# Kernel optimization log

Hardware: AMD Instinct MI355X
Metric: run time of the kernel (lower is better)

The kernel has to match this reference:

```python
"""Hybrid bidirectional encoder trunk: DEPTH interleaved layers applied to two request groups with shared weights.

Layer i: token mixer (i mod 2) -> cross-attention into memory tokens -> SwiGLU FFN.
Each sub-layer uses sandwich RMSNorm: x <- x + post_norm(sublayer(pre_norm(x))).
  mixer 0 (A): multi-scale centred average pooling minus identity, per-group linear map, per-channel scale.
  mixer 1 (B): gMLP spatial gating over 128-position chunks, one 128x128 matrix per head group (bidirectional, unmasked).
Inputs : x_prompt (BATCH, SEQ, D_MODEL), x_sample (DEC_BATCH, DEC_SEQ, D_MODEL),
         mem_prompt (BATCH, N_MEM, D_MODEL), mem_sample (DEC_BATCH, N_MEM, D_MODEL), weights.
Outputs: (y_prompt (BATCH, SEQ, D_MODEL), y_sample (DEC_BATCH, DEC_SEQ, D_MODEL)).
"""
import math
import jax, jax.numpy as jnp
from jax import lax

D_MODEL = 2048
BATCH = 4
SEQ = 2048
DEPTH = 4
DEC_BATCH = 8
DEC_SEQ = 2048

N_MIXERS = 2
N_POOL_LAYERS = (DEPTH + 1) // 2
N_GMLP_LAYERS = DEPTH // 2
POOL_WINDOWS = (2, 4, 8, 16)
N_POOL_GROUPS = len(POOL_WINDOWS)
POOL_GROUP_DIM = D_MODEL // N_POOL_GROUPS
CHUNK = 128
D_GATE = D_MODEL
N_SG_HEADS = 8
SG_HEAD_DIM = D_GATE // N_SG_HEADS
N_MEM = 256
N_XHEADS = 4
XHEAD_DIM = D_MODEL // N_XHEADS
D_FF = int(math.ceil((8 * D_MODEL / 3) / 256) * 256)
N_NORMS = 6
EPS = 1e-6


def rmsnorm(x, g):
    xf = x.astype(jnp.float32)
    r = xf * lax.rsqrt(jnp.mean(xf * xf, axis=-1, keepdims=True) + EPS)
    return (r * g.astype(jnp.float32)).astype(x.dtype)


def layernorm(x, g, b):
    xf = x.astype(jnp.float32)
    mu = jnp.mean(xf, axis=-1, keepdims=True)
    xc = xf - mu
    var = jnp.mean(xc * xc, axis=-1, keepdims=True)
    y = xc * lax.rsqrt(var + EPS) * g.astype(jnp.float32) + b.astype(jnp.float32)
    return y.astype(x.dtype)


def pool_mixer(x, w_group, scale):
    """x: (B,S,D). Group g averages over a centred window of POOL_WINDOWS[g] positions
    [t - w/2, t + w/2 - 1] (padding excluded), minus the token itself."""
    B, S, D = x.shape
    xf = x.astype(jnp.float32)
    c = jnp.concatenate([jnp.zeros((B, 1, D), jnp.float32), jnp.cumsum(xf, axis=1)], axis=1)
    c = c.reshape(B, S + 1, N_POOL_GROUPS, POOL_GROUP_DIM)
    t = jnp.arange(S, dtype=jnp.int32)[:, None]
    half = jnp.array(POOL_WINDOWS, dtype=jnp.int32)[None, :] // 2
    lo = jnp.clip(t - half, 0, S)
    hi = jnp.clip(t + half, 0, S)
    gidx = jnp.arange(N_POOL_GROUPS, dtype=jnp.int32)[None, :]
    win_sum = c[:, hi, gidx, :] - c[:, lo, gidx, :]
    count = (hi - lo).astype(jnp.float32)[None, :, :, None]
    diff = win_sum / count - xf.reshape(B, S, N_POOL_GROUPS, POOL_GROUP_DIM)
    y = jnp.einsum('bsgc,gcd->bsgd', diff.astype(x.dtype), w_group)
    return y.reshape(B, S, D) * scale


def gmlp_mixer(x, w_in, ln_g, ln_b, w_s, b_s, w_out):
    """Chunked spatial gating: u * (W_s v + b) within each 128-position chunk."""
    B, S, D = x.shape
    h = jax.nn.gelu(x @ w_in)
    u, v = h[..., :D_GATE], h[..., D_GATE:]
    v = layernorm(v, ln_g, ln_b)
    v = v.reshape(B, S // CHUNK, CHUNK, N_SG_HEADS, SG_HEAD_DIM)
    mixed = jnp.einsum('hpq,bnqhc->bnphc', w_s, v) + b_s.T[None, None, :, :, None]
    gated = u * mixed.reshape(B, S, D_GATE)
    return gated @ w_out


def cross_attention(x, mem, wq, wk, wv, wo):
    B, S, D = x.shape
    M = mem.shape[1]
    q = (x @ wq).reshape(B, S, N_XHEADS, XHEAD_DIM)
    k = (mem @ wk).reshape(B, M, N_XHEADS, XHEAD_DIM)
    v = (mem @ wv).reshape(B, M, N_XHEADS, XHEAD_DIM)
    s = jnp.einsum('bshd,bmhd->bhsm', q, k).astype(jnp.float32) * (XHEAD_DIM ** -0.5)
    p = jax.nn.softmax(s, axis=-1).astype(x.dtype)
    o = jnp.einsum('bhsm,bmhd->bshd', p, v).reshape(B, S, D)
    return o @ wo


def swiglu(x, w_gate, w_up, w_down):
    return (jax.nn.silu(x @ w_gate) * (x @ w_up)) @ w_down


def trunk(x, mem, norm_gains, mem_norm, pool_w, pool_scale, gmlp_w_in, gmlp_ln_g, gmlp_ln_b,
          gmlp_w_s, gmlp_b_s, gmlp_w_out, attn_wq, attn_wk, attn_wv, attn_wo,
          ffn_w_gate, ffn_w_up, ffn_w_down):
    for i in range(DEPTH):
        g = norm_gains[i]
        j = i // N_MIXERS
        h = rmsnorm(x, g[0])
        if i % N_MIXERS == 0:
            h = pool_mixer(h, pool_w[j], pool_scale[j])
        else:
            h = gmlp_mixer(h, gmlp_w_in[j], gmlp_ln_g[j], gmlp_ln_b[j], gmlp_w_s[j],
                           gmlp_b_s[j], gmlp_w_out[j])
        x = x + rmsnorm(h, g[1])
        memn = rmsnorm(mem, mem_norm[i])
        h = cross_attention(rmsnorm(x, g[2]), memn, attn_wq[i], attn_wk[i], attn_wv[i], attn_wo[i])
        x = x + rmsnorm(h, g[3])
        h = swiglu(rmsnorm(x, g[4]), ffn_w_gate[i], ffn_w_up[i], ffn_w_down[i])
        x = x + rmsnorm(h, g[5])
    return x


def setup_inputs(seed: int = 0) -> dict:
    key = jax.random.key(seed)
    ks = jax.random.split(key, 24)
    f32 = jnp.float32

    def nrm(k, shape, scale):
        return jax.random.normal(k, shape, f32) * scale

    return {
        "x_prompt": nrm(ks[0], (BATCH, SEQ, D_MODEL), 1.0),
        "x_sample": nrm(ks[1], (DEC_BATCH, DEC_SEQ, D_MODEL), 1.0),
        "mem_prompt": nrm(ks[2], (BATCH, N_MEM, D_MODEL), 1.0),
        "mem_sample": nrm(ks[3], (DEC_BATCH, N_MEM, D_MODEL), 1.0),
        "norm_gains": 1.0 + nrm(ks[4], (DEPTH, N_NORMS, D_MODEL), 0.05),
        "mem_norm": 1.0 + nrm(ks[5], (DEPTH, D_MODEL), 0.05),
        "pool_w": nrm(ks[6], (N_POOL_LAYERS, N_POOL_GROUPS, POOL_GROUP_DIM, POOL_GROUP_DIM), POOL_GROUP_DIM ** -0.5),
        "pool_scale": 1.0 + nrm(ks[7], (N_POOL_LAYERS, D_MODEL), 0.1),
        "gmlp_w_in": nrm(ks[8], (N_GMLP_LAYERS, D_MODEL, 2 * D_GATE), D_MODEL ** -0.5),
        "gmlp_ln_g": 1.0 + nrm(ks[9], (N_GMLP_LAYERS, D_GATE), 0.05),
        "gmlp_ln_b": nrm(ks[10], (N_GMLP_LAYERS, D_GATE), 0.02),
        "gmlp_w_s": nrm(ks[11], (N_GMLP_LAYERS, N_SG_HEADS, CHUNK, CHUNK), 0.5 * CHUNK ** -0.5),
        "gmlp_b_s": 1.0 + nrm(ks[12], (N_GMLP_LAYERS, N_SG_HEADS, CHUNK), 0.1),
        "gmlp_w_out": nrm(ks[13], (N_GMLP_LAYERS, D_GATE, D_MODEL), D_GATE ** -0.5),
        "attn_wq": nrm(ks[14], (DEPTH, D_MODEL, D_MODEL), D_MODEL ** -0.5),
        "attn_wk": nrm(ks[15], (DEPTH, D_MODEL, D_MODEL), D_MODEL ** -0.5),
        "attn_wv": nrm(ks[16], (DEPTH, D_MODEL, D_MODEL), D_MODEL ** -0.5),
        "attn_wo": nrm(ks[17], (DEPTH, D_MODEL, D_MODEL), D_MODEL ** -0.5),
        "ffn_w_gate": nrm(ks[18], (DEPTH, D_MODEL, D_FF), D_MODEL ** -0.5),
        "ffn_w_up": nrm(ks[19], (DEPTH, D_MODEL, D_FF), D_MODEL ** -0.5),
        "ffn_w_down": nrm(ks[20], (DEPTH, D_FF, D_MODEL), D_FF ** -0.5),
    }


def reference(x_prompt, x_sample, mem_prompt, mem_sample, norm_gains, mem_norm, pool_w, pool_scale,
              gmlp_w_in, gmlp_ln_g, gmlp_ln_b, gmlp_w_s, gmlp_b_s, gmlp_w_out,
              attn_wq, attn_wk, attn_wv, attn_wo, ffn_w_gate, ffn_w_up, ffn_w_down):
    y_prompt = trunk(x_prompt, mem_prompt, norm_gains, mem_norm, pool_w, pool_scale, gmlp_w_in,
                     gmlp_ln_g, gmlp_ln_b, gmlp_w_s, gmlp_b_s, gmlp_w_out, attn_wq, attn_wk,
                     attn_wv, attn_wo, ffn_w_gate, ffn_w_up, ffn_w_down)
    y_sample = trunk(x_sample, mem_sample, norm_gains, mem_norm, pool_w, pool_scale, gmlp_w_in,
                     gmlp_ln_g, gmlp_ln_b, gmlp_w_s, gmlp_b_s, gmlp_w_out, attn_wq, attn_wk,
                     attn_wv, attn_wo, ffn_w_gate, ffn_w_up, ffn_w_down)
    return (y_prompt, y_sample)
```

## Files before the change

kernel.hip:

```cpp
#include <hip/hip_runtime.h>
#include <cstdio>
#include <cstdint>

namespace mk {
#define LAS __attribute__((address_space(3)))
#define GAS __attribute__((address_space(1)))
typedef unsigned short bf16_t;
typedef short bf16x8 __attribute__((ext_vector_type(8)));
typedef float f32x4 __attribute__((ext_vector_type(4)));
typedef float f32x2 __attribute__((ext_vector_type(2)));
typedef unsigned u32x4 __attribute__((ext_vector_type(4)));
typedef unsigned u32x2 __attribute__((ext_vector_type(2)));

constexpr int D = 2048, SEQ = 2048, NB = 12, M = NB * SEQ, DEPTH = 4, NMEM = 256, MM = NB * NMEM, DFF = 5632, NH = 4, HD = 512, DG = 2048;
constexpr int NPROMPT_ROWS = 4 * SEQ, NPROMPT_MEM = 4 * NMEM;
constexpr float EPS = 1e-6f;
constexpr int NWAVES = 8, NTHREADS = 512, GRID = 256;
#ifndef PHASES
#define PHASES 0xFFFFF
#endif
#define PH(b) ((PHASES >> (b)) & 1)

constexpr size_t MiB = 1u << 20;
constexpr size_t WS_CTL = 0, CTL_BYTES = 1 * MiB;
constexpr size_t WS_WPOOL = 1 * MiB;
constexpr size_t WS_WS = WS_WPOOL + 4 * MiB;
constexpr size_t WS_WIN = WS_WS + 1 * MiB;
constexpr size_t WS_WOUT = WS_WIN + 32 * MiB;
constexpr size_t WS_WQ = WS_WOUT + 16 * MiB;
constexpr size_t WS_WK = WS_WQ + 32 * MiB;
constexpr size_t WS_WV = WS_WK + 32 * MiB;
constexpr size_t WS_WO = WS_WV + 32 * MiB;
constexpr size_t WS_WGU = WS_WO + 32 * MiB;
constexpr size_t WS_WDN = WS_WGU + 176 * MiB;
constexpr size_t WS_MEMBN = WS_WDN + 88 * MiB;
constexpr size_t WS_KMAT = WS_MEMBN + 12 * MiB;
constexpr size_t WS_VT = WS_KMAT + 48 * MiB;
constexpr size_t WS_XB = WS_VT + 48 * MiB;
constexpr size_t WS_HB = WS_XB + 96 * MiB;
constexpr size_t WS_BIG = WS_HB + 96 * MiB;
constexpr size_t WS_SSP = WS_BIG + 264 * MiB;
constexpr size_t WS_VST = WS_SSP + 3 * MiB;
constexpr size_t WS_RSP = WS_VST + 6 * MiB;
constexpr size_t WS_END = WS_RSP + 2 * MiB;
constexpr size_t BIG_U = 0, BIG_V = 96 * MiB, BIG_DA = 0, BIG_Q = 0, BIG_O = 96 * MiB, BIG_PT = 192 * MiB, BIG_HF = 0;
constexpr int CW_BAR = 4096;

constexpr int RING_BYTES = 131072, RED_OFF = RING_BYTES, RED_BYTES = 4096, MISC_OFF = RED_OFF + RED_BYTES, LDS_BYTES = 147456;

#define LDS_WAIT() asm volatile("s_waitcnt lgkmcnt(0)" ::: "memory")
#define VM_WAIT() asm volatile("s_waitcnt vmcnt(0)" ::: "memory")

#define XB_TMO      128
#define XB_XCNT(j)  (256  + 64 * (j))
#define XB_XSUB(j)  (1280 + 64 * (j))
#define XB_XGEN(j)  (2304 + 64 * (j))
#define XB_TOP      3328
#define XB_TOPGEN   3392
#define XCD_BAR_WORDS 3456
#define XB_SPIN_CAP (1u << 18)
__device__ __forceinline__ unsigned xb_ld(unsigned* p)              { return __hip_atomic_load(p, __ATOMIC_RELAXED, __HIP_MEMORY_SCOPE_AGENT); }
__device__ __forceinline__ unsigned xb_add(unsigned* p, unsigned v) { return __hip_atomic_fetch_add(p, v, __ATOMIC_RELAXED, __HIP_MEMORY_SCOPE_AGENT); }
__device__ __forceinline__ unsigned xb_xcc_id() { return (unsigned)__builtin_amdgcn_s_getreg((3 << 11) | 20) & 0xFu; }
#define XB_SPIN(cond, bar) do { unsigned _sp = 0; while (cond) { __builtin_amdgcn_s_sleep(1); \
    if ((++_sp & 255u) == 0u) { if (xb_ld(&(bar)[XB_TMO])) break; if (_sp > XB_SPIN_CAP) { atomicAdd(&(bar)[XB_TMO], 1u); break; } } } } while (0)
struct XcdBarrier { unsigned* bar; unsigned x; volatile LAS unsigned* st; };
__device__ __forceinline__ XcdBarrier xcd_barrier_post(unsigned* bar, volatile LAS unsigned* st) {
    XcdBarrier b; b.bar = bar; b.x = xb_xcc_id(); b.st = st;
    if (threadIdx.x == 0) (void)xb_add(&bar[XB_XCNT(b.x)], 1u);
    return b;
}
__device__ __forceinline__ void xcd_barrier_complete(unsigned* bar, unsigned x, unsigned& nloc, unsigned& nx) {
    const unsigned G = gridDim.x * gridDim.y * gridDim.z;
    unsigned sum, cnt, mine, sp = 0u;
    for (;;) {
        sum = 0u; cnt = 0u; mine = 0u;
#pragma unroll
        for (unsigned j = 0; j < 16; ++j) { const unsigned c = xb_ld(&bar[XB_XCNT(j)]); sum += c; cnt += (c > 0u) ? 1u : 0u; mine = (j == x) ? c : mine; }
        if (sum == G) break;
        __builtin_amdgcn_s_sleep(1);
        if ((++sp & 255u) == 0u) { if (xb_ld(&bar[XB_TMO])) break; if (sp > XB_SPIN_CAP) { atomicAdd(&bar[XB_TMO], 1u); break; } }
    }
    nloc = mine > 0u ? mine : 1u; nx = cnt > 0u ? cnt : 1u;
}
__device__ __forceinline__ void xcd_barrier(const XcdBarrier& b) {
    asm volatile("s_waitcnt vmcnt(0)" ::: "memory");
    __syncthreads();
    if (threadIdx.x == 0) {
        unsigned* bar = b.bar;
        __builtin_amdgcn_s_waitcnt(0);
        unsigned nloc = b.st[0], nx = b.st[1];
        if (nloc == 0u) { xcd_barrier_complete(bar, b.x, nloc, nx); b.st[0] = nloc; b.st[1] = nx; }
        const unsigned old = xb_add(&bar[XB_XSUB(b.x)], 1u);
        const unsigned gen = old / nloc;
        if (old + 1u == (gen + 1u) * nloc) {
            __builtin_amdgcn_fence(__ATOMIC_RELEASE, "agent");
            asm volatile("s_waitcnt vmcnt(0)" ::: "memory");
            const unsigned og = xb_add(&bar[XB_TOP], 1u);
            const unsigned tg = og / nx;
            if (og + 1u == (tg + 1u) * nx) xb_add(&bar[XB_TOPGEN], 1u);
            else XB_SPIN(xb_ld(&bar[XB_TOPGEN]) == tg, bar);
            __builtin_amdgcn_fence(__ATOMIC_ACQUIRE, "agent");
            xb_add(&bar[XB_XGEN(b.x)], 1u);
            asm volatile("s_waitcnt vmcnt(0)" ::: "memory");
        } else {
            XB_SPIN(xb_ld(&bar[XB_XGEN(b.x)]) == gen, bar);
            __builtin_amdgcn_fence(__ATOMIC_ACQUIRE, "agent");
            asm volatile("s_waitcnt vmcnt(0)" ::: "memory");
        }
    }
    __syncthreads();
}

__device__ __forceinline__ unsigned cvt_pk_bf16(float lo, float hi) { unsigned r; asm volatile("v_cvt_pk_bf16_f32 %0, %1, %2" : "=v"(r) : "v"(lo), "v"(hi)); return r; }
__device__ __forceinline__ float bf_lo(unsigned w) { return __uint_as_float(w << 16); }
__device__ __forceinline__ float bf_hi(unsigned w) { return __uint_as_float(w & 0xffff0000u); }
__device__ __forceinline__ float wave_sum(float v) {
#pragma unroll
    for (int o = 1; o < 64; o <<= 1) v += __shfl_xor(v, o);
    return v;
}
__device__ __forceinline__ float fast_exp(float x) { return __builtin_amdgcn_exp2f(x * 1.4426950408889634f); }
__device__ __forceinline__ float gelu_tanh_f(float x) {
    const float u = x * (1.5957691216057308f + 0.07135481282803448f * x * x);
    return x * __builtin_amdgcn_rcpf(1.f + fast_exp(-u));
}
__device__ __forceinline__ float silu_f(float x) { return x * __builtin_amdgcn_rcpf(1.f + fast_exp(-x)); }

constexpr int BM = 256, BK = 64, HALF = 128, HTB = HALF * BK * 2, NXCD = 8, WGM = 8;
__device__ __forceinline__ int lds_byte(int r, int c) { const int st = (r >> 4) * 2 + (c >> 5), rr = r & 15, cc = c & 31, ob = rr * 64 + cc * 2; return st * 1024 + (ob ^ (((ob >> 9) & 1) << 5)); }
__device__ __forceinline__ void stage_rc(int b, int& R, int& C) { const int st = b / 1024, sb = b % 1024, swz = sb ^ (((sb >> 9) & 1) << 5); R = (st >> 1) * 16 + swz / 64; C = (st & 1) * 32 + (swz % 64) / 2; }
__device__ __forceinline__ int perm32(int rho) { const int n = rho >> 4, i = rho & 15; return 8 * (i >> 2) + 4 * n + (i & 3); }

struct GU { const char* A; const char* B; int r0, c0, aux; };
struct Tile { int pm, pn; };
template <int nM, int nN> struct Order {
    static constexpr int nwg = nM * nN, G = GRID;
    __device__ __forceinline__ bool tile(int i, Tile& t) const {
        int c = (int)blockIdx.x; asm volatile("" : "+s"(c));
        const long L = (long)i * G + c; if (L >= nwg) return false;
        int wgid = (int)L; { const int q = nwg / NXCD, r = nwg % NXCD, xcd = wgid % NXCD, off = wgid / NXCD; wgid = (xcd < r ? xcd * (q + 1) : r * (q + 1) + (xcd - r) * q) + off; }
        const int nig = WGM * nN, gid = wgid / nig, fm = gid * WGM, gsz = (nM - fm) < WGM ? (nM - fm) : WGM;
        t.pm = fm + ((wgid % nig) % gsz); t.pn = (wgid % nig) / gsz; return true;
    }
};
template <class Epi, class Map, bool ALIGN_EPI>
__device__ __forceinline__ void gemm_phase(LAS unsigned char* lds, const Map& S, const Epi& E, const int K, const int lda, const int ldb) {
    int tid_ = threadIdx.x; asm volatile("" : "+v"(tid_));
    const int tid = tid_, wid = __builtin_amdgcn_readfirstlane(tid >> 6), lane = tid & 63, wr = wid >> 2, wc = wid & 3, fr = lane & 15, fq = lane >> 4;
    const int nt = K / BK;
    unsigned voffA[2], voffB[2];
#pragma unroll
    for (int i = 0; i < 2; ++i) { int R, C; stage_rc(tid * 16 + i * 8192, R, C); const int Rb = (R & ~31) + perm32(R & 31);
        voffA[i] = (unsigned)(R * lda + C) * 2u; voffB[i] = (unsigned)(Rb * ldb + C) * 2u; }
    const size_t kstep = (size_t)(BK * 2);
    const size_t hstepA = (size_t)HALF * lda * 2, hstepB = (size_t)HALF * ldb * 2;
    const unsigned ldsw = (unsigned)wid * 1024u;
    const int aoff = lds_byte(wr * 64 + fr, fq * 8), boff = lds_byte(wc * 32 + fr, fq * 8);
#define PG8_SA(b, h) (((b) * 2 + (h)) * HTB)
#define PG8_SB(b, h) ((4 + (b) * 2 + (h)) * HTB)
#define PG8_STAGE(bufoff, gbase, voff) do { _Pragma("unroll") for (int _i = 0; _i < 2; ++_i) \
        __builtin_amdgcn_global_load_lds((const unsigned*)((const char*)(gbase) + (voff)[_i]), (LAS unsigned*)(lds + (bufoff) + ldsw + _i * 8192), 16, 0, 0); } while (0)
#define PG8_LDA(dst, b, h) do { _Pragma("unroll") for (int m = 0; m < 4; ++m) _Pragma("unroll") for (int k = 0; k < 2; ++k) dst[m][k] = *(const LAS bf16x8*)(lds + PG8_SA(b, h) + aoff + m * 2048 + k * 1024); } while (0)
#define PG8_LDB(dst, b, h) do { _Pragma("unroll") for (int n = 0; n < 2; ++n) _Pragma("unroll") for (int k = 0; k < 2; ++k) dst[n][k] = *(const LAS bf16x8*)(lds + PG8_SB(b, h) + boff + n * 2048 + k * 1024); } while (0)
#define PG8_MMA(ai, bj, At, Bt) do { __builtin_amdgcn_s_setprio(1); _Pragma("unroll") for (int m = 0; m < 4; ++m) _Pragma("unroll") for (int n = 0; n < 2; ++n) _Pragma("unroll") for (int k = 0; k < 2; ++k) \
        acc[ai][bj][m][n] = __builtin_amdgcn_mfma_f32_16x16x32_bf16(Bt[n][k], At[m][k], acc[ai][bj][m][n], 0, 0, 0); __builtin_amdgcn_s_setprio(0); } while (0)
#define PG8_WAIT_V(n) asm volatile("s_waitcnt vmcnt(" #n ")" ::: "memory")
#define PG8_WAIT_L(n) asm volatile("s_waitcnt lgkmcnt(" #n ")" ::: "memory")
#define PG8_BAR __builtin_amdgcn_s_barrier()
#define PG8_SCHED __builtin_amdgcn_sched_barrier(0)
    GU cur, nxt; int ui = 0;
    if (!S.next(0, cur)) return;
    f32x4 acc[2][2][4][2];
#pragma unroll
    for (int a = 0; a < 2; ++a)
#pragma unroll
        for (int b = 0; b < 2; ++b)
#pragma unroll
            for (int m = 0; m < 4; ++m)
#pragma unroll
                for (int n = 0; n < 2; ++n) acc[a][b][m][n] = (f32x4){0.f, 0.f, 0.f, 0.f};
    bf16x8 At[4][2], B0[2][2], B1[2][2];
    const char* cA = cur.A; const char* cB = cur.B;
    PG8_STAGE(PG8_SB(0, 0), cB, voffB); PG8_STAGE(PG8_SB(0, 1), cB + hstepB, voffB); PG8_STAGE(PG8_SA(0, 0), cA, voffA); PG8_STAGE(PG8_SA(0, 1), cA + hstepA, voffA);
    if (wr == 1) PG8_BAR;
    PG8_WAIT_V(2); PG8_BAR;
    PG8_STAGE(PG8_SB(1, 0), cB + kstep, voffB); PG8_STAGE(PG8_SA(1, 0), cA + kstep, voffA); PG8_STAGE(PG8_SB(1, 1), cB + hstepB + kstep, voffB);
    PG8_WAIT_V(6); PG8_BAR;
    for (;;) {
        const bool has_next = S.next(ui + 1, nxt);
        const char* nA = has_next ? nxt.A : cA; const char* nB = has_next ? nxt.B : cB;
        for (int t = 0; t < nt; t += 2) {
            const bool last = (t == nt - 2);
            const char* a1 = cA + (size_t)(t + 1) * kstep;
            const char* a2 = last ? nA : cA + (size_t)(t + 2) * kstep; const char* b2 = last ? nB : cB + (size_t)(t + 2) * kstep;
            const char* a3 = a2 + kstep; const char* b3 = b2 + kstep;
            PG8_LDB(B0, 0, 0); PG8_LDB(B1, 0, 1); PG8_SCHED; PG8_LDA(At, 0, 0); PG8_STAGE(PG8_SA(1, 1), a1 + hstepA, voffA);
            PG8_WAIT_V(8); PG8_WAIT_L(0); PG8_BAR; PG8_MMA(0, 0, At, B0); PG8_MMA(0, 1, At, B1); PG8_BAR; PG8_SCHED;
            PG8_LDA(At, 0, 1); PG8_STAGE(PG8_SB(0, 0), b2, voffB); PG8_STAGE(PG8_SB(0, 1), b2 + hstepB, voffB); PG8_STAGE(PG8_SA(0, 0), a2, voffA);
            PG8_WAIT_V(8); PG8_WAIT_L(0); PG8_BAR; PG8_MMA(1, 0, At, B0); PG8_MMA(1, 1, At, B1); PG8_BAR; PG8_SCHED;
            PG8_LDB(B0, 1, 0); PG8_LDB(B1, 1, 1); PG8_SCHED; PG8_LDA(At, 1, 0); PG8_STAGE(PG8_SA(0, 1), a2 + hstepA, voffA);
            PG8_WAIT_V(8); PG8_WAIT_L(0); PG8_BAR; PG8_MMA(0, 0, At, B0); PG8_MMA(0, 1, At, B1); PG8_BAR; PG8_SCHED;
            PG8_LDA(At, 1, 1); PG8_STAGE(PG8_SB(1, 0), b3, voffB); PG8_STAGE(PG8_SB(1, 1), b3 + hstepB, voffB); PG8_STAGE(PG8_SA(1, 0), a3, voffA);
            PG8_WAIT_V(8); PG8_WAIT_L(0); PG8_BAR; PG8_MMA(1, 0, At, B0); PG8_MMA(1, 1, At, B1); PG8_BAR; PG8_SCHED;
        }
        if constexpr (ALIGN_EPI) { if (wr == 0) PG8_BAR; }
        E(acc, cur, wr, wc, fr, fq, lds);
        if (!has_next) break;
#pragma unroll
        for (int a = 0; a < 2; ++a)
#pragma unroll
            for (int b = 0; b < 2; ++b)
#pragma unroll
                for (int m = 0; m < 4; ++m)
#pragma unroll
                    for (int n = 0; n < 2; ++n) acc[a][b][m][n] = (f32x4){0.f, 0.f, 0.f, 0.f};
        cur = nxt; cA = nA; cB = nB; ++ui;
        if constexpr (ALIGN_EPI) { if (wr == 1) PG8_BAR; }
    }
    PG8_WAIT_V(0);
    if constexpr (!ALIGN_EPI) { if (wr == 0) PG8_BAR; }
    PG8_BAR;
#undef PG8_SA
#undef PG8_SB
#undef PG8_STAGE
#undef PG8_LDA
#undef PG8_LDB
#undef PG8_MMA
#undef PG8_WAIT_V
#undef PG8_WAIT_L
#undef PG8_BAR
#undef PG8_SCHED
}

template <int nM, int nN, int c0mul> struct MapReg {
    Order<nM, nN> o; const char* A; const char* B; size_t astep, bstep;
    __device__ __forceinline__ bool next(int i, GU& u) const { Tile t; if (!o.tile(i, t)) return false;
        u.A = A + (size_t)t.pm * astep; u.B = B + (size_t)t.pn * bstep; u.r0 = t.pm * BM; u.c0 = t.pn * c0mul; u.aux = t.pn; return true; }
};
struct MapPool {
    Order<M / BM, D / BM> o; const char* A; const char* B;
    __device__ __forceinline__ bool next(int i, GU& u) const { Tile t; if (!o.tile(i, t)) return false;
        u.A = A + ((size_t)t.pm * BM * D + (size_t)(t.pn >> 1) * 512) * 2; u.B = B + (size_t)t.pn * BM * 512 * 2; u.r0 = t.pm * BM; u.c0 = t.pn * BM; u.aux = t.pn; return true; }
};
struct MapS {
    Order<M / BM, NH> o; const char* Q; const char* Kl;
    __device__ __forceinline__ bool next(int i, GU& u) const { Tile t; if (!o.tile(i, t)) return false;
        u.A = Q + ((size_t)t.pm * BM * D + (size_t)t.pn * HD) * 2; u.B = Kl + ((size_t)(t.pm >> 3) * NMEM * (4 * D) + (size_t)t.pn * HD) * 2; u.r0 = t.pm * BM; u.c0 = t.pn * NMEM; u.aux = t.pn; return true; }
};
struct MapPV {
    Order<M / BM, D / BM> o; const char* P; const char* Vl;
    __device__ __forceinline__ bool next(int i, GU& u) const { Tile t; if (!o.tile(i, t)) return false;
        u.A = P + ((size_t)t.pm * BM * 1024 + (size_t)(t.pn >> 1) * NMEM) * 2; u.B = Vl + ((size_t)t.pn * BM * MM + (size_t)(t.pm >> 3) * NMEM) * 2; u.r0 = t.pm * BM; u.c0 = t.pn * BM; u.aux = t.pn >> 1; return true; }
};

template <bool SS> struct EpiPlain {
    bf16_t* O; int ldc; float* ssp;
    __device__ __forceinline__ void operator()(const f32x4 (&acc)[2][2][4][2], const GU& u, int wr, int wc, int fr, int fq, LAS unsigned char*) const {
        const int row0 = u.r0 + wr * 64 + fr, col0 = u.c0 + wc * 32 + 8 * fq;
#pragma unroll
        for (int ai = 0; ai < 2; ++ai)
#pragma unroll
            for (int m = 0; m < 4; ++m) { const int row = row0 + ai * HALF + m * 16; bf16_t* rowp = O + (size_t)row * ldc + col0; float s = 0.f;
#pragma unroll
                for (int bj = 0; bj < 2; ++bj) { const f32x4 v0 = acc[ai][bj][m][0], v1 = acc[ai][bj][m][1];
                    if (SS) s += (v0[0] * v0[0] + v0[1] * v0[1]) + (v0[2] * v0[2] + v0[3] * v0[3]) + (v1[0] * v1[0] + v1[1] * v1[1]) + (v1[2] * v1[2] + v1[3] * v1[3]);
                    u32x4 w; w.x = cvt_pk_bf16(v0[0], v0[1]); w.y = cvt_pk_bf16(v0[2], v0[3]); w.z = cvt_pk_bf16(v1[0], v1[1]); w.w = cvt_pk_bf16(v1[2], v1[3]);
                    *(u32x4*)(rowp + bj * HALF) = w; }
                if (SS) { s += __shfl_xor(s, 16); s += __shfl_xor(s, 32); if (fq == 0) ssp[(size_t)row * 32 + (u.c0 >> 8) * 4 + wc] = s; } }
    }
};
struct EpiGeluUV {
    bf16_t* U; bf16_t* V; float* vst;
    __device__ __forceinline__ void operator()(const f32x4 (&acc)[2][2][4][2], const GU& u, int wr, int wc, int fr, int fq, LAS unsigned char*) const {
        const bool isv = u.c0 >= DG; const int cbase = isv ? u.c0 - DG : u.c0; bf16_t* O = isv ? V : U;
        const int row0 = u.r0 + wr * 64 + fr, col0 = cbase + wc * 32 + 8 * fq;
#pragma unroll
        for (int ai = 0; ai < 2; ++ai)
#pragma unroll
            for (int m = 0; m < 4; ++m) { const int row = row0 + ai * HALF + m * 16; bf16_t* rowp = O + (size_t)row * DG + col0; float s = 0.f, q = 0.f;
#pragma unroll
                for (int bj = 0; bj < 2; ++bj) { f32x4 v0 = acc[ai][bj][m][0], v1 = acc[ai][bj][m][1];
#pragma unroll
                    for (int e = 0; e < 4; ++e) { v0[e] = gelu_tanh_f(v0[e]); v1[e] = gelu_tanh_f(v1[e]); }
                    s += (v0[0] + v0[1]) + (v0[2] + v0[3]) + (v1[0] + v1[1]) + (v1[2] + v1[3]);
                    q += (v0[0] * v0[0] + v0[1] * v0[1]) + (v0[2] * v0[2] + v0[3] * v0[3]) + (v1[0] * v1[0] + v1[1] * v1[1]) + (v1[2] * v1[2] + v1[3] * v1[3]);
                    u32x4 w; w.x = cvt_pk_bf16(v0[0], v0[1]); w.y = cvt_pk_bf16(v0[2], v0[3]); w.z = cvt_pk_bf16(v1[0], v1[1]); w.w = cvt_pk_bf16(v1[2], v1[3]);
                    *(u32x4*)(rowp + bj * HALF) = w; }
                if (isv) { s += __shfl_xor(s, 16); s += __shfl_xor(s, 32); q += __shfl_xor(q, 16); q += __shfl_xor(q, 32);
                    if (fq == 0) *(f32x2*)(vst + ((size_t)row * 32 + (cbase >> 8) * 4 + wc) * 2) = (f32x2){s, q}; } }
    }
};
struct EpiSwiglu {
    bf16_t* HF;
    __device__ __forceinline__ void operator()(const f32x4 (&acc)[2][2][4][2], const GU& u, int wr, int wc, int fr, int fq, LAS unsigned char*) const {
        const int row0 = u.r0 + wr * 64 + fr, col0 = u.c0 + wc * 32 + 8 * fq;
#pragma unroll
        for (int ai = 0; ai < 2; ++ai)
#pragma unroll
            for (int m = 0; m < 4; ++m) { const int row = row0 + ai * HALF + m * 16; float o[8];
#pragma unroll
                for (int n = 0; n < 2; ++n)
#pragma unroll
                    for (int e = 0; e < 4; ++e) o[n * 4 + e] = silu_f(acc[ai][0][m][n][e]) * acc[ai][1][m][n][e];
                u32x4 w; w.x = cvt_pk_bf16(o[0], o[1]); w.y = cvt_pk_bf16(o[2], o[3]); w.z = cvt_pk_bf16(o[4], o[5]); w.w = cvt_pk_bf16(o[6], o[7]);
                *(u32x4*)(HF + (size_t)row * DFF + col0) = w; }
    }
};
struct EpiSoftmax {
    bf16_t* PT; float* rsp;
    __device__ __forceinline__ void operator()(const f32x4 (&acc)[2][2][4][2], const GU& u, int wr, int wc, int fr, int fq, LAS unsigned char* lds) const {
        LAS float* red = (LAS float*)(lds + RED_OFF);
#pragma unroll
        for (int ai = 0; ai < 2; ++ai)
#pragma unroll
            for (int m = 0; m < 4; ++m) { float mx = -3.0e38f;
#pragma unroll
                for (int bj = 0; bj < 2; ++bj)
#pragma unroll
                    for (int n = 0; n < 2; ++n)
#pragma unroll
                        for (int e = 0; e < 4; ++e) mx = fmaxf(mx, acc[ai][bj][m][n][e]);
                mx = fmaxf(mx, __shfl_xor(mx, 16)); mx = fmaxf(mx, __shfl_xor(mx, 32));
                if (fq == 0) red[(ai * HALF + wr * 64 + m * 16 + fr) * 4 + wc] = mx; }
        asm volatile("s_waitcnt lgkmcnt(0)" ::: "memory"); __builtin_amdgcn_s_barrier(); asm volatile("" ::: "memory");
        const int row0 = u.r0 + wr * 64 + fr, col0 = u.c0 + wc * 32 + 8 * fq;
#pragma unroll
        for (int ai = 0; ai < 2; ++ai)
#pragma unroll
            for (int m = 0; m < 4; ++m) { const int rl = ai * HALF + wr * 64 + m * 16 + fr; const int row = row0 + ai * HALF + m * 16;
                const f32x4 r4 = *(const LAS f32x4*)(red + rl * 4); const float mx = fmaxf(fmaxf(r4[0], r4[1]), fmaxf(r4[2], r4[3])) * 1.4426950408889634f;
                float s = 0.f; bf16_t* rowp = PT + (size_t)row * 1024 + col0;
#pragma unroll
                for (int bj = 0; bj < 2; ++bj) { f32x4 v0 = acc[ai][bj][m][0], v1 = acc[ai][bj][m][1];
#pragma unroll
                    for (int e = 0; e < 4; ++e) { v0[e] = __builtin_amdgcn_exp2f(v0[e] * 1.4426950408889634f - mx); v1[e] = __builtin_amdgcn_exp2f(v1[e] * 1.4426950408889634f - mx); }
                    s += (v0[0] + v0[1]) + (v0[2] + v0[3]) + (v1[0] + v1[1]) + (v1[2] + v1[3]);
                    u32x4 w; w.x = cvt_pk_bf16(v0[0], v0[1]); w.y = cvt_pk_bf16(v0[2], v0[3]); w.z = cvt_pk_bf16(v1[0], v1[1]); w.w = cvt_pk_bf16(v1[2], v1[3]);
                    *(u32x4*)(rowp + bj * HALF) = w; }
                s += __shfl_xor(s, 16); s += __shfl_xor(s, 32);
                if (fq == 0) rsp[(size_t)row * 16 + u.aux * 4 + wc] = s; }
    }
};
struct EpiPV {
    bf16_t* OB; const float* rsp;
    __device__ __forceinline__ void operator()(const f32x4 (&acc)[2][2][4][2], const GU& u, int wr, int wc, int fr, int fq, LAS unsigned char*) const {
        const int row0 = u.r0 + wr * 64 + fr, col0 = u.c0 + wc * 32 + 8 * fq;
#pragma unroll
        for (int ai = 0; ai < 2; ++ai)
#pragma unroll
            for (int m = 0; m < 4; ++m) { const int row = row0 + ai * HALF + m * 16; bf16_t* rowp = OB + (size_t)row * D + col0;
                const f32x4 r4 = *(const f32x4*)(rsp + (size_t)row * 16 + u.aux * 4); const float inv = 1.f / ((r4[0] + r4[1]) + (r4[2] + r4[3]));
#pragma unroll
                for (int bj = 0; bj < 2; ++bj) { const f32x4 v0 = acc[ai][bj][m][0] * inv, v1 = acc[ai][bj][m][1] * inv;
                    u32x4 w; w.x = cvt_pk_bf16(v0[0], v0[1]); w.y = cvt_pk_bf16(v0[2], v0[3]); w.z = cvt_pk_bf16(v1[0], v1[1]); w.w = cvt_pk_bf16(v1[2], v1[3]);
                    *(u32x4*)(rowp + bj * HALF) = w; } }
    }
};

struct Args { const float* in[21]; float* out; unsigned char* ws; };
struct Frame { LAS unsigned char* lds; int tid, lane, wave, vcu; static constexpr int G = GRID; };
__device__ __forceinline__ Frame make_frame(LAS unsigned char* lds) {
    Frame F; F.lds = lds; int t_ = threadIdx.x; asm volatile("" : "+v"(t_)); F.tid = t_; F.lane = F.tid & 63; F.wave = __builtin_amdgcn_readfirstlane(F.tid >> 6);
    int bx = blockIdx.x; asm volatile("" : "+s"(bx)); F.vcu = (bx % 8) * (GRID / 8) + bx / 8; return F; }

__device__ __forceinline__ void tr_item(const float* W, int ldw, int K, const float* kg, const float* ng, float cmul, bf16_t* WT, int blk, int blkstride, int blkoff,
                                        LAS float* scr, int item, int nblk, int lane) {
    const int kb = item / nblk, nb = item % nblk, k0 = 64 * kb, n0 = 32 * nb;
    const float gn = (ng ? ng[n0 + (lane & 31)] : 1.f) * cmul;
#pragma unroll 8
    for (int i = 0; i < 32; ++i) { const int kk = 2 * i + (lane >> 5); const float gk = kg ? kg[k0 + kk] : 1.f;
        scr[kk * 33 + (lane & 31)] = W[(size_t)(k0 + kk) * ldw + n0 + (lane & 31)] * (gk * gn); }
    LDS_WAIT(); asm volatile("" ::: "memory");
    const int c = lane & 7;
    const int rbase = (n0 / blk) * blkstride + blkoff + (n0 % blk);
#pragma unroll
    for (int j = 0; j < 4; ++j) { const int n = (lane >> 3) + 8 * j; const LAS float* s = scr + (8 * c) * 33 + n;
        u32x4 o; o.x = cvt_pk_bf16(s[0 * 33], s[1 * 33]); o.y = cvt_pk_bf16(s[2 * 33], s[3 * 33]); o.z = cvt_pk_bf16(s[4 * 33], s[5 * 33]); o.w = cvt_pk_bf16(s[6 * 33], s[7 * 33]);
        *(u32x4*)(WT + (size_t)(rbase + n) * K + k0 + 8 * c) = o; }
    LDS_WAIT(); asm volatile("" ::: "memory");
}
__device__ __forceinline__ void tr_job(const Frame& F, int& base, const float* W, int ldw, int K, int N, const float* kg, const float* ng, float cmul, bf16_t* WT, int blk, int blkstride, int blkoff) {
    const int NGW = GRID * NWAVES, gw = F.vcu * NWAVES + F.wave;
    LAS float* scr = (LAS float*)(F.lds + F.wave * 16384);
    const int nblk = N / 32, nitems = (K / 64) * nblk;
    int first = (gw - (base % NGW) + NGW) % NGW;
    for (int it = first; it < nitems; it += NGW) tr_item(W, ldw, K, kg, ng, cmul, WT, blk, blkstride, blkoff, scr, it, nblk, F.lane);
    base += nitems;
}

__device__ __forceinline__ void norm_row_to_bf16(const float* src, float* dstx, bf16_t* dstb, int lane) {
    f32x4 v[8]; float ss = 0.f;
#pragma unroll
    for (int j = 0; j < 4; ++j) { const f32x4* p = (const f32x4*)(src + j * 512 + lane * 8); v[2 * j] = p[0]; v[2 * j + 1] = p[1]; }
#pragma unroll
    for (int j = 0; j < 8; ++j) ss += (v[j][0] * v[j][0] + v[j][1] * v[j][1]) + (v[j][2] * v[j][2] + v[j][3] * v[j][3]);
    const float rinv = rsqrtf(wave_sum(ss) * (1.f / D) + EPS);
#pragma unroll
    for (int j = 0; j < 4; ++j) {
        if (dstx) { f32x4* p = (f32x4*)(dstx + j * 512 + lane * 8); p[0] = v[2 * j]; p[1] = v[2 * j + 1]; }
        const f32x4 a = v[2 * j] * rinv, b = v[2 * j + 1] * rinv;
        u32x4 w; w.x = cvt_pk_bf16(a[0], a[1]); w.y = cvt_pk_bf16(a[2], a[3]); w.z = cvt_pk_bf16(b[0], b[1]); w.w = cvt_pk_bf16(b[2], b[3]);
        *(u32x4*)(dstb + j * 512 + lane * 8) = w; }
}

template <bool WRITE_XB>
__device__ __forceinline__ void row_pass(const Frame& F, float* X, const bf16_t* HB, const float* ssp, const float* g, bf16_t* XBp) {
    const int NGW = GRID * NWAVES, gw = F.vcu * NWAVES + F.wave, lane = F.lane;
    f32x4 gv[8];
#pragma unroll
    for (int j = 0; j < 4; ++j) { const f32x4* p = (const f32x4*)(g + j * 512 + lane * 8); gv[2 * j] = p[0]; gv[2 * j + 1] = p[1]; }
    for (int row = gw; row < M; row += NGW) {
        float* xr = X + (size_t)row * D; const bf16_t* hr = HB + (size_t)row * D;
        f32x4 v[8]; u32x4 hw[4];
#pragma unroll
        for (int j = 0; j < 4; ++j) { const f32x4* p = (const f32x4*)(xr + j * 512 + lane * 8); v[2 * j] = p[0]; v[2 * j + 1] = p[1]; hw[j] = *(const u32x4*)(hr + j * 512 + lane * 8); }
        const float part = lane < 32 ? ssp[(size_t)row * 32 + lane] : 0.f;
        const float rh = rsqrtf(wave_sum(part) * (1.f / D) + EPS);
        float ss = 0.f;
#pragma unroll
        for (int j = 0; j < 4; ++j) {
            f32x4 h0 = (f32x4){bf_lo(hw[j].x), bf_hi(hw[j].x), bf_lo(hw[j].y), bf_hi(hw[j].y)}, h1 = (f32x4){bf_lo(hw[j].z), bf_hi(hw[j].z), bf_lo(hw[j].w), bf_hi(hw[j].w)};
            v[2 * j] = v[2 * j] + h0 * rh * gv[2 * j]; v[2 * j + 1] = v[2 * j + 1] + h1 * rh * gv[2 * j + 1];
            f32x4* p = (f32x4*)(xr + j * 512 + lane * 8); p[0] = v[2 * j]; p[1] = v[2 * j + 1];
            ss += (v[2 * j][0] * v[2 * j][0] + v[2 * j][1] * v[2 * j][1]) + (v[2 * j][2] * v[2 * j][2] + v[2 * j][3] * v[2 * j][3]);
            ss += (v[2 * j + 1][0] * v[2 * j + 1][0] + v[2 * j + 1][1] * v[2 * j + 1][1]) + (v[2 * j + 1][2] * v[2 * j + 1][2] + v[2 * j + 1][3] * v[2 * j + 1][3]); }
        if (WRITE_XB) {
            const float rinv = rsqrtf(wave_sum(ss) * (1.f / D) + EPS); bf16_t* br = XBp + (size_t)row * D;
#pragma unroll
            for (int j = 0; j < 4; ++j) { const f32x4 a = v[2 * j] * rinv, b = v[2 * j + 1] * rinv;
                u32x4 w; w.x = cvt_pk_bf16(a[0], a[1]); w.y = cvt_pk_bf16(a[2], a[3]); w.z = cvt_pk_bf16(b[0], b[1]); w.w = cvt_pk_bf16(b[2], b[3]);
                *(u32x4*)(br + j * 512 + lane * 8) = w; } }
    }
}

__device__ __forceinline__ void ld8(const bf16_t* p, float (&o)[8]) { const u32x4 w = *(const u32x4*)p; o[0] = bf_lo(w.x); o[1] = bf_hi(w.x); o[2] = bf_lo(w.y); o[3] = bf_hi(w.y); o[4] = bf_lo(w.z); o[5] = bf_hi(w.z); o[6] = bf_lo(w.w); o[7] = bf_hi(w.w); }
__device__ __forceinline__ void pool_pre(const Frame& F, const bf16_t* XBp, bf16_t* DA) {
    const int gt = F.vcu * NTHREADS + F.tid, NT = GRID * NTHREADS;
    for (int it = gt; it < (M / 16) * (D / 8); it += NT) {
        const int cc = it % (D / 8), rb = it / (D / 8); const int half = 1 << (cc >> 6);
        const int r0 = rb * 16, t0 = r0 % SEQ; const bf16_t* base = XBp + (size_t)(r0 - t0) * D + cc * 8;
        float s[8];
#pragma unroll
        for (int e = 0; e < 8; ++e) s[e] = 0.f;
        for (int tt = t0 - half; tt < t0 + half - 1; ++tt) if (tt >= 0 && tt < SEQ) { float v[8]; ld8(base + (size_t)tt * D, v);
#pragma unroll
            for (int e = 0; e < 8; ++e) s[e] += v[e]; }
        for (int t = t0; t < t0 + 16; ++t) {
            const int ta = t + half - 1;
            if (ta < SEQ) { float v[8]; ld8(base + (size_t)ta * D, v);
#pragma unroll
                for (int e = 0; e < 8; ++e) s[e] += v[e]; }
            const int lo = t - half > 0 ? t - half : 0, hi = t + half < SEQ ? t + half : SEQ; const float ic = 1.f / (float)(hi - lo);
            float c[8], o[8]; ld8(base + (size_t)t * D, c);
#pragma unroll
            for (int e = 0; e < 8; ++e) o[e] = s[e] * ic - c[e];
            u32x4 w; w.x = cvt_pk_bf16(o[0], o[1]); w.y = cvt_pk_bf16(o[2], o[3]); w.z = cvt_pk_bf16(o[4], o[5]); w.w = cvt_pk_bf16(o[6], o[7]);
            *(u32x4*)(DA + (size_t)(r0 - t0 + t) * D + cc * 8) = w;
            const int ts = t - half;
            if (ts >= 0) { float v[8]; ld8(base + (size_t)ts * D, v);
#pragma unroll
                for (int e = 0; e < 8; ++e) s[e] -= v[e]; }
        }
    }
}

__device__ __forceinline__ int tswz(int c) { return ((c & 3) ^ ((((c >> 3) ^ (c >> 7)) & 1) | (((c >> 6) & 1) << 1))) | (((c >> 4) & 3) << 2); }
__device__ __forceinline__ void spatial_phase(const Frame& F, const bf16_t* U, const bf16_t* V, const float* vst, const bf16_t* Wsb, const float* bs, const float* lng, const float* lnb, bf16_t* GATED) {
    LAS unsigned char* T = F.lds; LAS f32x2* st = (LAS f32x2*)(F.lds + 65536);
    const int tid = F.tid, lane = F.lane, w = F.wave;
    for (int idx = F.vcu; idx < (M / 128) * 8; idx += GRID) {
        const int chunk = idx >> 3, head = idx & 7; const size_t rowb = (size_t)chunk * 128;
        __syncthreads();
        if (tid < 128) { const f32x4* p = (const f32x4*)(vst + (rowb + tid) * 64); float s = 0.f, q = 0.f;
#pragma unroll
            for (int i = 0; i < 16; ++i) { const f32x4 x = p[i]; s += x[0] + x[2]; q += x[1] + x[3]; }
            const float mu = s * (1.f / DG); const float var = q * (1.f / DG) - mu * mu; st[tid] = (f32x2){mu, rsqrtf(fmaxf(var, 0.f) + EPS)}; }
        __syncthreads();
        {
            const int c8 = (tid & 31) * 8, qg = tid >> 5; float lg[8], lb[8];
#pragma unroll
            for (int e = 0; e < 8; ++e) { lg[e] = lng[head * 256 + c8 + e]; lb[e] = lnb[head * 256 + c8 + e]; }
            float x[8][8];
#pragma unroll
            for (int r = 0; r < 8; ++r) { const int q = qg * 8 + r; float v[8]; ld8(V + (rowb + q) * DG + head * 256 + c8, v); const f32x2 ms = st[q];
#pragma unroll
                for (int e = 0; e < 8; ++e) x[r][e] = (v[e] - ms.x) * ms.y * lg[e] + lb[e]; }
#pragma unroll
            for (int e = 0; e < 8; ++e) { const int c = c8 + e; u32x4 wv; wv.x = cvt_pk_bf16(x[0][e], x[1][e]); wv.y = cvt_pk_bf16(x[2][e], x[3][e]); wv.z = cvt_pk_bf16(x[4][e], x[5][e]); wv.w = cvt_pk_bf16(x[6][e], x[7][e]);
                *(LAS u32x4*)(T + c * 256 + ((qg ^ tswz(c)) << 4)) = wv; }
        }
        bf16x8 wf[4];
#pragma unroll
        for (int ks = 0; ks < 4; ++ks) wf[ks] = *(const bf16x8*)(Wsb + ((size_t)head * 128 + 16 * w + (lane & 15)) * 128 + ks * 32 + (lane >> 4) * 8);
        __syncthreads();
        f32x4 acc[16];
#pragma unroll
        for (int nb = 0; nb < 16; ++nb) acc[nb] = (f32x4){0.f, 0.f, 0.f, 0.f};
        const int s = lane & 15, kq = lane >> 4;
#pragma unroll
        for (int nb = 0; nb < 16; ++nb) { const int c = 64 * (nb >> 2) + 16 * (s >> 2) + 4 * (nb & 3) + (s & 3); const int sw = tswz(c);
#pragma unroll
            for (int ks = 0; ks < 4; ++ks) { const bf16x8 tf = *(const LAS bf16x8*)(T + c * 256 + (((ks * 4 + kq) ^ sw) << 4));
                acc[nb] = __builtin_amdgcn_mfma_f32_16x16x32_bf16(tf, wf[ks], acc[nb], 0, 0, 0); } }
        const int p = 16 * w + (lane & 15), g4 = lane >> 4; const float bias = bs[head * 128 + p];
        const size_t orow = (rowb + p) * DG + head * 256;
#pragma unroll
        for (int a = 0; a < 4; ++a) { float ua[8], ub[8]; ld8(U + orow + 64 * a + 16 * g4, ua); ld8(U + orow + 64 * a + 16 * g4 + 8, ub);
            float o[16];
#pragma unroll
            for (int b = 0; b < 2; ++b)
#pragma unroll
                for (int e = 0; e < 4; ++e) { o[4 * b + e] = ua[4 * b + e] * (acc[4 * a + b][e] + bias); o[8 + 4 * b + e] = ub[4 * b + e] * (acc[4 * a + 2 + b][e] + bias); }
            u32x4 w0, w1; w0.x = cvt_pk_bf16(o[0], o[1]); w0.y = cvt_pk_bf16(o[2], o[3]); w0.z = cvt_pk_bf16(o[4], o[5]); w0.w = cvt_pk_bf16(o[6], o[7]);
            w1.x = cvt_pk_bf16(o[8], o[9]); w1.y = cvt_pk_bf16(o[10], o[11]); w1.z = cvt_pk_bf16(o[12], o[13]); w1.w = cvt_pk_bf16(o[14], o[15]);
            *(u32x4*)(GATED + orow + 64 * a + 16 * g4) = w0; *(u32x4*)(GATED + orow + 64 * a + 16 * g4 + 8) = w1; }
    }
    __syncthreads();
}

__device__ __forceinline__ const __attribute__((address_space(4))) Args* kargs() {
    const __attribute__((address_space(4))) Args* p = (const __attribute__((address_space(4))) Args*)__builtin_amdgcn_kernarg_segment_ptr();
    asm volatile("" : "+s"(p));
    return p;
}
#define KIN(k) (kargs()->in[k])
#define WSP(off) (kargs()->ws + (off))
#define x_prompt KIN(0)
#define x_sample KIN(1)
#define mem_prompt KIN(2)
#define mem_sample KIN(3)
#define norm_gains KIN(4)
#define mem_norm KIN(5)
#define pool_w KIN(6)
#define pool_scale KIN(7)
#define gmlp_w_in KIN(8)
#define gmlp_ln_g KIN(9)
#define gmlp_ln_b KIN(10)
#define gmlp_w_s KIN(11)
#define gmlp_b_s KIN(12)
#define gmlp_w_out KIN(13)
#define attn_wq KIN(14)
#define attn_wk KIN(15)
#define attn_wv KIN(16)
#define attn_wo KIN(17)
#define ffn_w_gate KIN(18)
#define ffn_w_up KIN(19)
#define ffn_w_down KIN(20)
#define X (kargs()->out)
#define WPOOL ((bf16_t*)WSP(WS_WPOOL))
#define WSB ((bf16_t*)WSP(WS_WS))
#define WIN ((bf16_t*)WSP(WS_WIN))
#define WOUT ((bf16_t*)WSP(WS_WOUT))
#define WQ ((bf16_t*)WSP(WS_WQ))
#define WK ((bf16_t*)WSP(WS_WK))
#define WV ((bf16_t*)WSP(WS_WV))
#define WO ((bf16_t*)WSP(WS_WO))
#define WGU ((bf16_t*)WSP(WS_WGU))
#define WDN ((bf16_t*)WSP(WS_WDN))
#define MEMBN ((bf16_t*)WSP(WS_MEMBN))
#define KMAT ((bf16_t*)WSP(WS_KMAT))
#define VT ((bf16_t*)WSP(WS_VT))
#define XB ((bf16_t*)WSP(WS_XB))
#define HB ((bf16_t*)WSP(WS_HB))
#define SSP ((float*)WSP(WS_SSP))
#define VST ((float*)WSP(WS_VST))
#define RSP ((float*)WSP(WS_RSP))
#define UB ((bf16_t*)WSP(WS_BIG + BIG_U))
#define VB ((bf16_t*)WSP(WS_BIG + BIG_V))
#define DA ((bf16_t*)WSP(WS_BIG + BIG_DA))
#define QB ((bf16_t*)WSP(WS_BIG + BIG_Q))
#define OB ((bf16_t*)WSP(WS_BIG + BIG_O))
#define PT ((bf16_t*)WSP(WS_BIG + BIG_PT))
#define HF ((bf16_t*)WSP(WS_BIG + BIG_HF))
#define GATED XB

#define GRID_BAR() do { XcdBarrier _b; _b.bar = (unsigned*)WSP(WS_CTL) + CW_BAR; _b.x = xb_xcc_id(); _b.st = (volatile LAS unsigned*)(lds + MISC_OFF) + 8; xcd_barrier(_b); } while (0)
#define MK_STEP (size_t)BM * D * 2
__global__ void __launch_bounds__(NTHREADS, 2) mega_fwd(Args args) {
    extern __shared__ __attribute__((aligned(16))) unsigned char lds_raw[];
    LAS unsigned char* const lds = (LAS unsigned char*)lds_raw; (void)args;
    if (gridDim.x != GRID) return;
    { volatile LAS unsigned* MISC = (volatile LAS unsigned*)(lds + MISC_OFF); if (threadIdx.x < 32) MISC[threadIdx.x] = 0u; __syncthreads();
      (void)xcd_barrier_post((unsigned*)WSP(WS_CTL) + CW_BAR, MISC + 8); }

    {
        const Frame F = make_frame(lds); const int NGW = GRID * NWAVES, gw = F.vcu * NWAVES + F.wave;
        int base = 0;
        if (PH(0)) for (int i = 0; i < DEPTH; ++i) {
            const float* g = norm_gains + (size_t)i * 6 * D;
            tr_job(F, base, attn_wq + (size_t)i * D * D, D, D, D, g + 2 * D, nullptr, 0.04419417382415922f, WQ + (size_t)i * D * D, D, D, 0);
            tr_job(F, base, attn_wk + (size_t)i * D * D, D, D, D, mem_norm + (size_t)i * D, nullptr, 1.f, WK + (size_t)i * D * D, D, D, 0);
            tr_job(F, base, attn_wv + (size_t)i * D * D, D, D, D, mem_norm + (size_t)i * D, nullptr, 1.f, WV + (size_t)i * D * D, D, D, 0);
            tr_job(F, base, attn_wo + (size_t)i * D * D, D, D, D, nullptr, nullptr, 1.f, WO + (size_t)i * D * D, D, D, 0);
            tr_job(F, base, ffn_w_gate + (size_t)i * D * DFF, DFF, D, DFF, g + 4 * D, nullptr, 1.f, WGU + (size_t)i * 2 * DFF * D, 128, 256, 0);
            tr_job(F, base, ffn_w_up + (size_t)i * D * DFF, DFF, D, DFF, g + 4 * D, nullptr, 1.f, WGU + (size_t)i * 2 * DFF * D, 128, 256, 128);
            tr_job(F, base, ffn_w_down + (size_t)i * DFF * D, D, DFF, D, nullptr, nullptr, 1.f, WDN + (size_t)i * D * DFF, D, D, 0);
        }
        if (PH(0)) for (int j = 0; j < 2; ++j) {
            const float* g0p = norm_gains + (size_t)(2 * j) * 6 * D;
            const float* g0g = norm_gains + (size_t)(2 * j + 1) * 6 * D;
            for (int gq = 0; gq < 4; ++gq)
                tr_job(F, base, pool_w + ((size_t)j * 4 + gq) * 512 * 512, 512, 512, 512, g0p + gq * 512, pool_scale + (size_t)j * D + gq * 512, 1.f, WPOOL + ((size_t)j * 4 + gq) * 512 * 512, 512, 512, 0);
            tr_job(F, base, gmlp_w_in + (size_t)j * D * 2 * DG, 2 * DG, D, 2 * DG, g0g, nullptr, 1.f, WIN + (size_t)j * 2 * DG * D, 2 * DG, 2 * DG, 0);
            tr_job(F, base, gmlp_w_out + (size_t)j * DG * D, D, DG, D, nullptr, nullptr, 1.f, WOUT + (size_t)j * D * DG, D, D, 0);
        }
        if (PH(1)) for (int i = (F.vcu * NTHREADS + F.tid) * 8; i < 2 * 8 * 128 * 128; i += GRID * NTHREADS * 8) { const f32x4 a = *(const f32x4*)(gmlp_w_s + i), b = *(const f32x4*)(gmlp_w_s + i + 4);
            u32x4 w; w.x = cvt_pk_bf16(a[0], a[1]); w.y = cvt_pk_bf16(a[2], a[3]); w.z = cvt_pk_bf16(b[0], b[1]); w.w = cvt_pk_bf16(b[2], b[3]); *(u32x4*)(WSB + i) = w; }
        if (PH(1)) for (int r = gw; r < MM; r += NGW) { const float* src = r < NPROMPT_MEM ? mem_prompt + (size_t)r * D : mem_sample + (size_t)(r - NPROMPT_MEM) * D; norm_row_to_bf16(src, nullptr, MEMBN + (size_t)r * D, F.lane); }
        if (PH(1)) for (int r = gw; r < M; r += NGW) { const float* src = r < NPROMPT_ROWS ? x_prompt + (size_t)r * D : x_sample + (size_t)(r - NPROMPT_ROWS) * D; norm_row_to_bf16(src, X + (size_t)r * D, XB + (size_t)r * D, F.lane); }
    }
    GRID_BAR();
    if (PH(2)) {
        MapReg<MM / BM, (4 * D) / BM, BM> mp; mp.A = (const char*)MEMBN; mp.B = (const char*)WK; mp.astep = MK_STEP; mp.bstep = MK_STEP;
        EpiPlain<false> E{KMAT, 4 * D, nullptr};
        gemm_phase<EpiPlain<false>, MapReg<MM / BM, (4 * D) / BM, BM>, false>(lds, mp, E, D, D, D);
    }
    if (PH(2)) {
        MapReg<(4 * D) / BM, MM / BM, BM> mp; mp.A = (const char*)WV; mp.B = (const char*)MEMBN; mp.astep = MK_STEP; mp.bstep = MK_STEP;
        EpiPlain<false> E{VT, MM, nullptr};
        gemm_phase<EpiPlain<false>, MapReg<(4 * D) / BM, MM / BM, BM>, false>(lds, mp, E, D, D, D);
    }
    GRID_BAR();

    for (int layer = 0; layer < DEPTH; ++layer) {
        if ((layer & 1) == 0) {
            if (PH(3)) pool_pre(make_frame(lds), XB, DA);
            GRID_BAR();
            if (PH(4)) {   MapPool mp; mp.A = (const char*)DA; mp.B = (const char*)(WPOOL + (size_t)(layer >> 1) * 4 * 512 * 512);
                EpiPlain<true> E{HB, D, SSP};
                gemm_phase<EpiPlain<true>, MapPool, false>(lds, mp, E, 512, D, 512); }
            GRID_BAR();
        } else {
            if (PH(5)) {   MapReg<M / BM, (2 * DG) / BM, BM> mp; mp.A = (const char*)XB; mp.B = (const char*)(WIN + (size_t)(layer >> 1) * 2 * DG * D); mp.astep = MK_STEP; mp.bstep = MK_STEP;
                EpiGeluUV E{UB, VB, VST};
                gemm_phase<EpiGeluUV, MapReg<M / BM, (2 * DG) / BM, BM>, false>(lds, mp, E, D, D, D); }
            GRID_BAR();
            if (PH(6)) { const int j = layer >> 1; spatial_phase(make_frame(lds), UB, VB, VST, WSB + (size_t)j * 8 * 128 * 128, gmlp_b_s + (size_t)j * 8 * 128, gmlp_ln_g + (size_t)j * DG, gmlp_ln_b + (size_t)j * DG, GATED); }
            GRID_BAR();
            if (PH(7)) {   MapReg<M / BM, D / BM, BM> mp; mp.A = (const char*)GATED; mp.B = (const char*)(WOUT + (size_t)(layer >> 1) * D * DG); mp.astep = MK_STEP; mp.bstep = MK_STEP;
                EpiPlain<true> E{HB, D, SSP};
                gemm_phase<EpiPlain<true>, MapReg<M / BM, D / BM, BM>, false>(lds, mp, E, DG, DG, DG); }
            GRID_BAR();
        }
        if (PH(8)) row_pass<true>(make_frame(lds), X, HB, SSP, norm_gains + ((size_t)layer * 6 + 1) * D, XB);
        GRID_BAR();
        if (PH(9)) {   MapReg<M / BM, D / BM, BM> mp; mp.A = (const char*)XB; mp.B = (const char*)(WQ + (size_t)layer * D * D); mp.astep = MK_STEP; mp.bstep = MK_STEP;
            EpiPlain<false> E{QB, D, nullptr};
            gemm_phase<EpiPlain<false>, MapReg<M / BM, D / BM, BM>, false>(lds, mp, E, D, D, D); }
        GRID_BAR();
        if (PH(10)) {   MapS mp; mp.Q = (const char*)QB; mp.Kl = (const char*)(KMAT + (size_t)layer * D);
            EpiSoftmax E{PT, RSP};
            gemm_phase<EpiSoftmax, MapS, true>(lds, mp, E, HD, D, 4 * D); }
        GRID_BAR();
        if (PH(11)) {   MapPV mp; mp.P = (const char*)PT; mp.Vl = (const char*)(VT + (size_t)layer * D * MM);
            EpiPV E{OB, RSP};
            gemm_phase<EpiPV, MapPV, false>(lds, mp, E, NMEM, 1024, MM); }
        GRID_BAR();
        if (PH(12)) {   MapReg<M / BM, D / BM, BM> mp; mp.A = (const char*)OB; mp.B = (const char*)(WO + (size_t)layer * D * D); mp.astep = MK_STEP; mp.bstep = MK_STEP;
            EpiPlain<true> E{HB, D, SSP};
            gemm_phase<EpiPlain<true>, MapReg<M / BM, D / BM, BM>, false>(lds, mp, E, D, D, D); }
        GRID_BAR();
        if (PH(8)) row_pass<true>(make_frame(lds), X, HB, SSP, norm_gains + ((size_t)layer * 6 + 3) * D, XB);
        GRID_BAR();
        if (PH(13)) {   MapReg<M / BM, (2 * DFF) / BM, 128> mp; mp.A = (const char*)XB; mp.B = (const char*)(WGU + (size_t)layer * 2 * DFF * D); mp.astep = MK_STEP; mp.bstep = MK_STEP;
            EpiSwiglu E{HF};
            gemm_phase<EpiSwiglu, MapReg<M / BM, (2 * DFF) / BM, 128>, false>(lds, mp, E, D, D, D); }
        GRID_BAR();
        if (PH(14)) {   MapReg<M / BM, D / BM, BM> mp; mp.A = (const char*)HF; mp.B = (const char*)(WDN + (size_t)layer * D * DFF); mp.astep = (size_t)BM * DFF * 2; mp.bstep = (size_t)BM * DFF * 2;
            EpiPlain<true> E{HB, D, SSP};
            gemm_phase<EpiPlain<true>, MapReg<M / BM, D / BM, BM>, false>(lds, mp, E, DFF, DFF, DFF); }
        GRID_BAR();
        if (layer < DEPTH - 1) { if (PH(8)) row_pass<true>(make_frame(lds), X, HB, SSP, norm_gains + ((size_t)layer * 6 + 5) * D, XB); GRID_BAR(); }
        else if (PH(15)) row_pass<false>(make_frame(lds), X, HB, SSP, norm_gains + ((size_t)layer * 6 + 5) * D, XB);
    }
}
}

static void mk_launch(void* const* d_in, void* d_out, void* d_ws, size_t ws_size, hipStream_t stream) {
    static int ok = 0;
    if (ok == 0) {
        ok = -1;
        if (ws_size < mk::WS_END) { fprintf(stderr, "kernel_launch: workspace too small (%zu < %zu)\n", ws_size, (size_t)mk::WS_END); return; }
        if (hipFuncSetAttribute((const void*)mk::mega_fwd, hipFuncAttributeMaxDynamicSharedMemorySize, mk::LDS_BYTES) != hipSuccess) { fprintf(stderr, "kernel_launch: hipFuncSetAttribute failed\n"); return; }
        int dev = 0, cus = 0, per_cu = 0;
        (void)hipGetDevice(&dev); (void)hipDeviceGetAttribute(&cus, hipDeviceAttributeMultiprocessorCount, dev);
        (void)hipOccupancyMaxActiveBlocksPerMultiprocessor(&per_cu, (const void*)mk::mega_fwd, mk::NTHREADS, mk::LDS_BYTES);
        (void)hipGetLastError();
        if (cus < mk::GRID || per_cu < 1) { fprintf(stderr, "kernel_launch: needs %d CUs with one resident block each (cus %d, per_cu %d)\n", mk::GRID, cus, per_cu); return; }
        ok = 1;
    }
    if (ok < 0) return;
    (void)hipMemsetAsync((char*)d_ws + mk::WS_CTL, 0, mk::CTL_BYTES, stream);
    mk::Args a{};
    for (int i = 0; i < 21; ++i) a.in[i] = (const float*)d_in[i];
    a.out = (float*)d_out; a.ws = (unsigned char*)d_ws;
    hipLaunchKernelGGL(mk::mega_fwd, dim3(mk::GRID), dim3(mk::NTHREADS), mk::LDS_BYTES, stream, a);
}

extern "C" void kernel_launch(void* const* d_in, const int* in_sizes, int n_in, void* d_out, int out_size, void* d_ws, size_t ws_size, hipStream_t stream) {
    (void)in_sizes; (void)n_in; (void)out_size;
    mk_launch(d_in, d_out, d_ws, ws_size, stream);
}
```

Baseline: 10.79 ms.

## Keep residual stream in bf16 and fold RMSNorm scale into GEMM epilogues

The fp32 residual array X is removed. The residual is now kept only as a bf16 un-normalised XB, and a per-row inverse RMS (RINV) is stored. The downstream GEMM epilogues (Q projection, gMLP in-projection, SwiGLU) and pool_pre multiply by rinv instead of reading pre-normalised activations. This cuts the fp32 read/write traffic in every row pass. The cost is accumulating the residual in bf16, which risks precision drift. Debug macros for repeating phases and doubling barriers are also added, and GATED is moved to UB.

```diff
diff --git a/kernel.hip b/kernel.hip
--- a/kernel.hip
+++ b/kernel.hip
@@ -20,6 +20,19 @@
 #define PHASES 0xFFFFF
 #endif
 #define PH(b) ((PHASES >> (b)) & 1)
+#ifndef MK_ALIGN
+#define MK_ALIGN false
+#endif
+#ifndef BARX2
+#define BARX2 0
+#endif
+#ifndef ROWPROBE
+#define ROWPROBE 0
+#endif
+#ifndef REPEAT
+#define REPEAT 0
+#endif
+#define REP(b) for (int _r = 0; _r < 1 + ((REPEAT >> (b)) & 1); ++_r)
 
 constexpr size_t MiB = 1u << 20;
 constexpr size_t WS_CTL = 0, CTL_BYTES = 1 * MiB;
@@ -42,7 +55,8 @@
 constexpr size_t WS_SSP = WS_BIG + 264 * MiB;
 constexpr size_t WS_VST = WS_SSP + 3 * MiB;
 constexpr size_t WS_RSP = WS_VST + 6 * MiB;
-constexpr size_t WS_END = WS_RSP + 2 * MiB;
+constexpr size_t WS_RINV = WS_RSP + 2 * MiB;
+constexpr size_t WS_END = WS_RINV + 1 * MiB;
 constexpr size_t BIG_U = 0, BIG_V = 96 * MiB, BIG_DA = 0, BIG_Q = 0, BIG_O = 96 * MiB, BIG_PT = 192 * MiB, BIG_HF = 0;
 constexpr int CW_BAR = 4096;
 
@@ -254,16 +268,18 @@
         u.A = P + ((size_t)t.pm * BM * 1024 + (size_t)(t.pn >> 1) * NMEM) * 2; u.B = Vl + ((size_t)t.pn * BM * MM + (size_t)(t.pm >> 3) * NMEM) * 2; u.r0 = t.pm * BM; u.c0 = t.pn * BM; u.aux = t.pn >> 1; return true; }
 };
 
-template <bool SS> struct EpiPlain {
-    bf16_t* O; int ldc; float* ssp;
+template <bool SS, bool RS = false> struct EpiPlain {
+    bf16_t* O; int ldc; float* ssp; const float* rinv;
     __device__ __forceinline__ void operator()(const f32x4 (&acc)[2][2][4][2], const GU& u, int wr, int wc, int fr, int fq, LAS unsigned char*) const {
         const int row0 = u.r0 + wr * 64 + fr, col0 = u.c0 + wc * 32 + 8 * fq;
 #pragma unroll
         for (int ai = 0; ai < 2; ++ai)
 #pragma unroll
             for (int m = 0; m < 4; ++m) { const int row = row0 + ai * HALF + m * 16; bf16_t* rowp = O + (size_t)row * ldc + col0; float s = 0.f;
-#pragma unroll
-                for (int bj = 0; bj < 2; ++bj) { const f32x4 v0 = acc[ai][bj][m][0], v1 = acc[ai][bj][m][1];
+                const float r = RS ? rinv[row] : 1.f;
+#pragma unroll
+                for (int bj = 0; bj < 2; ++bj) { f32x4 v0 = acc[ai][bj][m][0], v1 = acc[ai][bj][m][1];
+                    if (RS) { v0 = v0 * r; v1 = v1 * r; }
                     if (SS) s += (v0[0] * v0[0] + v0[1] * v0[1]) + (v0[2] * v0[2] + v0[3] * v0[3]) + (v1[0] * v1[0] + v1[1] * v1[1]) + (v1[2] * v1[2] + v1[3] * v1[3]);
                     u32x4 w; w.x = cvt_pk_bf16(v0[0], v0[1]); w.y = cvt_pk_bf16(v0[2], v0[3]); w.z = cvt_pk_bf16(v1[0], v1[1]); w.w = cvt_pk_bf16(v1[2], v1[3]);
                     *(u32x4*)(rowp + bj * HALF) = w; }
@@ -271,7 +287,7 @@
     }
 };
 struct EpiGeluUV {
-    bf16_t* U; bf16_t* V; float* vst;
+    bf16_t* U; bf16_t* V; float* vst; const float* rinv;
     __device__ __forceinline__ void operator()(const f32x4 (&acc)[2][2][4][2], const GU& u, int wr, int wc, int fr, int fq, LAS unsigned char*) const {
         const bool isv = u.c0 >= DG; const int cbase = isv ? u.c0 - DG : u.c0; bf16_t* O = isv ? V : U;
         const int row0 = u.r0 + wr * 64 + fr, col0 = cbase + wc * 32 + 8 * fq;
@@ -279,10 +295,11 @@
         for (int ai = 0; ai < 2; ++ai)
 #pragma unroll
             for (int m = 0; m < 4; ++m) { const int row = row0 + ai * HALF + m * 16; bf16_t* rowp = O + (size_t)row * DG + col0; float s = 0.f, q = 0.f;
+                const float r = rinv[row];
 #pragma unroll
                 for (int bj = 0; bj < 2; ++bj) { f32x4 v0 = acc[ai][bj][m][0], v1 = acc[ai][bj][m][1];
 #pragma unroll
-                    for (int e = 0; e < 4; ++e) { v0[e] = gelu_tanh_f(v0[e]); v1[e] = gelu_tanh_f(v1[e]); }
+                    for (int e = 0; e < 4; ++e) { v0[e] = gelu_tanh_f(v0[e] * r); v1[e] = gelu_tanh_f(v1[e] * r); }
                     s += (v0[0] + v0[1]) + (v0[2] + v0[3]) + (v1[0] + v1[1]) + (v1[2] + v1[3]);
                     q += (v0[0] * v0[0] + v0[1] * v0[1]) + (v0[2] * v0[2] + v0[3] * v0[3]) + (v1[0] * v1[0] + v1[1] * v1[1]) + (v1[2] * v1[2] + v1[3] * v1[3]);
                     u32x4 w; w.x = cvt_pk_bf16(v0[0], v0[1]); w.y = cvt_pk_bf16(v0[2], v0[3]); w.z = cvt_pk_bf16(v1[0], v1[1]); w.w = cvt_pk_bf16(v1[2], v1[3]);
@@ -292,17 +309,17 @@
     }
 };
 struct EpiSwiglu {
-    bf16_t* HF;
+    bf16_t* HF; const float* rinv;
     __device__ __forceinline__ void operator()(const f32x4 (&acc)[2][2][4][2], const GU& u, int wr, int wc, int fr, int fq, LAS unsigned char*) const {
         const int row0 = u.r0 + wr * 64 + fr, col0 = u.c0 + wc * 32 + 8 * fq;
 #pragma unroll
         for (int ai = 0; ai < 2; ++ai)
 #pragma unroll
-            for (int m = 0; m < 4; ++m) { const int row = row0 + ai * HALF + m * 16; float o[8];
+            for (int m = 0; m < 4; ++m) { const int row = row0 + ai * HALF + m * 16; float o[8]; const float r = rinv[row];
 #pragma unroll
                 for (int n = 0; n < 2; ++n)
 #pragma unroll
-                    for (int e = 0; e < 4; ++e) o[n * 4 + e] = silu_f(acc[ai][0][m][n][e]) * acc[ai][1][m][n][e];
+                    for (int e = 0; e < 4; ++e) o[n * 4 + e] = silu_f(acc[ai][0][m][n][e] * r) * (acc[ai][1][m][n][e] * r);
                 u32x4 w; w.x = cvt_pk_bf16(o[0], o[1]); w.y = cvt_pk_bf16(o[2], o[3]); w.z = cvt_pk_bf16(o[4], o[5]); w.w = cvt_pk_bf16(o[6], o[7]);
                 *(u32x4*)(HF + (size_t)row * DFF + col0) = w; }
     }
@@ -389,76 +406,78 @@
     base += nitems;
 }
 
-__device__ __forceinline__ void norm_row_to_bf16(const float* src, float* dstx, bf16_t* dstb, int lane) {
+template <bool NORM>
+__device__ __forceinline__ void row_to_bf16(const float* src, bf16_t* dstb, float* rinv_out, int lane) {
     f32x4 v[8]; float ss = 0.f;
 #pragma unroll
     for (int j = 0; j < 4; ++j) { const f32x4* p = (const f32x4*)(src + j * 512 + lane * 8); v[2 * j] = p[0]; v[2 * j + 1] = p[1]; }
 #pragma unroll
     for (int j = 0; j < 8; ++j) ss += (v[j][0] * v[j][0] + v[j][1] * v[j][1]) + (v[j][2] * v[j][2] + v[j][3] * v[j][3]);
-    const float rinv = rsqrtf(wave_sum(ss) * (1.f / D) + EPS);
+    const float rinv = rsqrtf(wave_sum(ss) * (1.f / D) + EPS); const float sc = NORM ? rinv : 1.f;
+    if (!NORM && lane == 0) *rinv_out = rinv;
 #pragma unroll
     for (int j = 0; j < 4; ++j) {
-        if (dstx) { f32x4* p = (f32x4*)(dstx + j * 512 + lane * 8); p[0] = v[2 * j]; p[1] = v[2 * j + 1]; }
-        const f32x4 a = v[2 * j] * rinv, b = v[2 * j + 1] * rinv;
+        const f32x4 a = v[2 * j] * sc, b = v[2 * j + 1] * sc;
         u32x4 w; w.x = cvt_pk_bf16(a[0], a[1]); w.y = cvt_pk_bf16(a[2], a[3]); w.z = cvt_pk_bf16(b[0], b[1]); w.w = cvt_pk_bf16(b[2], b[3]);
         *(u32x4*)(dstb + j * 512 + lane * 8) = w; }
 }
 
-template <bool WRITE_XB>
-__device__ __forceinline__ void row_pass(const Frame& F, float* X, const bf16_t* HB, const float* ssp, const float* g, bf16_t* XBp) {
+template <bool FINAL>
+__device__ __forceinline__ void row_pass(const Frame& F, bf16_t* XBp, const bf16_t* HB, const float* ssp, const float* g, float* rinv_out, float* OUT) {
     const int NGW = GRID * NWAVES, gw = F.vcu * NWAVES + F.wave, lane = F.lane;
     f32x4 gv[8];
 #pragma unroll
     for (int j = 0; j < 4; ++j) { const f32x4* p = (const f32x4*)(g + j * 512 + lane * 8); gv[2 * j] = p[0]; gv[2 * j + 1] = p[1]; }
     for (int row = gw; row < M; row += NGW) {
-        float* xr = X + (size_t)row * D; const bf16_t* hr = HB + (size_t)row * D;
-        f32x4 v[8]; u32x4 hw[4];
-#pragma unroll
-        for (int j = 0; j < 4; ++j) { const f32x4* p = (const f32x4*)(xr + j * 512 + lane * 8); v[2 * j] = p[0]; v[2 * j + 1] = p[1]; hw[j] = *(const u32x4*)(hr + j * 512 + lane * 8); }
+        bf16_t* xr = XBp + (size_t)row * D; const bf16_t* hr = HB + (size_t)row * D;
+        u32x4 xw[4], hw[4];
+#pragma unroll
+        for (int j = 0; j < 4; ++j) { xw[j] = *(const u32x4*)(xr + j * 512 + lane * 8); hw[j] = *(const u32x4*)(hr + j * 512 + lane * 8); }
         const float part = lane < 32 ? ssp[(size_t)row * 32 + lane] : 0.f;
         const float rh = rsqrtf(wave_sum(part) * (1.f / D) + EPS);
         float ss = 0.f;
 #pragma unroll
         for (int j = 0; j < 4; ++j) {
-            f32x4 h0 = (f32x4){bf_lo(hw[j].x), bf_hi(hw[j].x), bf_lo(hw[j].y), bf_hi(hw[j].y)}, h1 = (f32x4){bf_lo(hw[j].z), bf_hi(hw[j].z), bf_lo(hw[j].w), bf_hi(hw[j].w)};
-            v[2 * j] = v[2 * j] + h0 * rh * gv[2 * j]; v[2 * j + 1] = v[2 * j + 1] + h1 * rh * gv[2 * j + 1];
-            f32x4* p = (f32x4*)(xr + j * 512 + lane * 8); p[0] = v[2 * j]; p[1] = v[2 * j + 1];
-            ss += (v[2 * j][0] * v[2 * j][0] + v[2 * j][1] * v[2 * j][1]) + (v[2 * j][2] * v[2 * j][2] + v[2 * j][3] * v[2 * j][3]);
-            ss += (v[2 * j + 1][0] * v[2 * j + 1][0] + v[2 * j + 1][1] * v[2 * j + 1][1]) + (v[2 * j + 1][2] * v[2 * j + 1][2] + v[2 * j + 1][3] * v[2 * j + 1][3]); }
-        if (WRITE_XB) {
-            const float rinv = rsqrtf(wave_sum(ss) * (1.f / D) + EPS); bf16_t* br = XBp + (size_t)row * D;
-#pragma unroll
-            for (int j = 0; j < 4; ++j) { const f32x4 a = v[2 * j] * rinv, b = v[2 * j + 1] * rinv;
+            const f32x4 x0 = (f32x4){bf_lo(xw[j].x), bf_hi(xw[j].x), bf_lo(xw[j].y), bf_hi(xw[j].y)}, x1 = (f32x4){bf_lo(xw[j].z), bf_hi(xw[j].z), bf_lo(xw[j].w), bf_hi(xw[j].w)};
+            const f32x4 h0 = (f32x4){bf_lo(hw[j].x), bf_hi(hw[j].x), bf_lo(hw[j].y), bf_hi(hw[j].y)}, h1 = (f32x4){bf_lo(hw[j].z), bf_hi(hw[j].z), bf_lo(hw[j].w), bf_hi(hw[j].w)};
+            const f32x4 a = x0 + h0 * rh * gv[2 * j], b = x1 + h1 * rh * gv[2 * j + 1];
+            if (FINAL) { f32x4* p = (f32x4*)(OUT + (size_t)row * D + j * 512 + lane * 8); p[0] = a; p[1] = b; }
+            else { ss += (a[0] * a[0] + a[1] * a[1]) + (a[2] * a[2] + a[3] * a[3]) + (b[0] * b[0] + b[1] * b[1]) + (b[2] * b[2] + b[3] * b[3]);
                 u32x4 w; w.x = cvt_pk_bf16(a[0], a[1]); w.y = cvt_pk_bf16(a[2], a[3]); w.z = cvt_pk_bf16(b[0], b[1]); w.w = cvt_pk_bf16(b[2], b[3]);
-                *(u32x4*)(br + j * 512 + lane * 8) = w; } }
+                *(u32x4*)(xr + j * 512 + lane * 8) = w; } }
+        if (!FINAL) { const float rinv = rsqrtf(wave_sum(ss) * (1.f / D) + EPS); if (lane == 0) rinv_out[row] = rinv; }
     }
 }
 
 __device__ __forceinline__ void ld8(const bf16_t* p, float (&o)[8]) { const u32x4 w = *(const u32x4*)p; o[0] = bf_lo(w.x); o[1] = bf_hi(w.x); o[2] = bf_lo(w.y); o[3] = bf_hi(w.y); o[4] = bf_lo(w.z); o[5] = bf_hi(w.z); o[6] = bf_lo(w.w); o[7] = bf_hi(w.w); }
-__device__ __forceinline__ void pool_pre(const Frame& F, const bf16_t* XBp, bf16_t* DA) {
+__device__ __forceinline__ void ld8s(const bf16_t* p, float sc, float (&o)[8]) { ld8(p, o);
+#pragma unroll
+    for (int e = 0; e < 8; ++e) o[e] *= sc; }
+__device__ __forceinline__ void pool_pre(const Frame& F, const bf16_t* XBp, const float* rinv, bf16_t* DA) {
     const int gt = F.vcu * NTHREADS + F.tid, NT = GRID * NTHREADS;
     for (int it = gt; it < (M / 16) * (D / 8); it += NT) {
         const int cc = it % (D / 8), rb = it / (D / 8); const int half = 1 << (cc >> 6);
         const int r0 = rb * 16, t0 = r0 % SEQ; const bf16_t* base = XBp + (size_t)(r0 - t0) * D + cc * 8;
+        const float* rb0 = rinv + (r0 - t0);
         float s[8];
 #pragma unroll
         for (int e = 0; e < 8; ++e) s[e] = 0.f;
-        for (int tt = t0 - half; tt < t0 + half - 1; ++tt) if (tt >= 0 && tt < SEQ) { float v[8]; ld8(base + (size_t)tt * D, v);
+        for (int tt = t0 - half; tt < t0 + half - 1; ++tt) if (tt >= 0 && tt < SEQ) { float v[8]; ld8s(base + (size_t)tt * D, rb0[tt], v);
 #pragma unroll
             for (int e = 0; e < 8; ++e) s[e] += v[e]; }
         for (int t = t0; t < t0 + 16; ++t) {
             const int ta = t + half - 1;
-            if (ta < SEQ) { float v[8]; ld8(base + (size_t)ta * D, v);
+            if (ta < SEQ) { float v[8]; ld8s(base + (size_t)ta * D, rb0[ta], v);
 #pragma unroll
                 for (int e = 0; e < 8; ++e) s[e] += v[e]; }
             const int lo = t - half > 0 ? t - half : 0, hi = t + half < SEQ ? t + half : SEQ; const float ic = 1.f / (float)(hi - lo);
-            float c[8], o[8]; ld8(base + (size_t)t * D, c);
+            float c[8], o[8]; ld8s(base + (size_t)t * D, rb0[t], c);
 #pragma unroll
             for (int e = 0; e < 8; ++e) o[e] = s[e] * ic - c[e];
             u32x4 w; w.x = cvt_pk_bf16(o[0], o[1]); w.y = cvt_pk_bf16(o[2], o[3]); w.z = cvt_pk_bf16(o[4], o[5]); w.w = cvt_pk_bf16(o[6], o[7]);
             *(u32x4*)(DA + (size_t)(r0 - t0 + t) * D + cc * 8) = w;
             const int ts = t - half;
-            if (ts >= 0) { float v[8]; ld8(base + (size_t)ts * D, v);
+            if (ts >= 0) { float v[8]; ld8s(base + (size_t)ts * D, rb0[ts], v);
 #pragma unroll
                 for (int e = 0; e < 8; ++e) s[e] -= v[e]; }
         }
@@ -566,6 +585,7 @@
 #define SSP ((float*)WSP(WS_SSP))
 #define VST ((float*)WSP(WS_VST))
 #define RSP ((float*)WSP(WS_RSP))
+#define RINV ((float*)WSP(WS_RINV))
 #define UB ((bf16_t*)WSP(WS_BIG + BIG_U))
 #define VB ((bf16_t*)WSP(WS_BIG + BIG_V))
 #define DA ((bf16_t*)WSP(WS_BIG + BIG_DA))
@@ -573,9 +593,9 @@
 #define OB ((bf16_t*)WSP(WS_BIG + BIG_O))
 #define PT ((bf16_t*)WSP(WS_BIG + BIG_PT))
 #define HF ((bf16_t*)WSP(WS_BIG + BIG_HF))
-#define GATED XB
-
-#define GRID_BAR() do { XcdBarrier _b; _b.bar = (unsigned*)WSP(WS_CTL) + CW_BAR; _b.x = xb_xcc_id(); _b.st = (volatile LAS unsigned*)(lds + MISC_OFF) + 8; xcd_barrier(_b); } while (0)
+#define GATED UB
+
+#define GRID_BAR() do { XcdBarrier _b; _b.bar = (unsigned*)WSP(WS_CTL) + CW_BAR; _b.x = xb_xcc_id(); _b.st = (volatile LAS unsigned*)(lds + MISC_OFF) + 8; xcd_barrier(_b); if (BARX2) xcd_barrier(_b); } while (0)
 #define MK_STEP (size_t)BM * D * 2
 __global__ void __launch_bounds__(NTHREADS, 2) mega_fwd(Args args) {
     extern __shared__ __attribute__((aligned(16))) unsigned char lds_raw[];
@@ -587,7 +607,7 @@
     {
         const Frame F = make_frame(lds); const int NGW = GRID * NWAVES, gw = F.vcu * NWAVES + F.wave;
         int base = 0;
-        if (PH(0)) for (int i = 0; i < DEPTH; ++i) {
+        if (PH(0)) REP(0) for (int i = 0; i < DEPTH; ++i) {
             const float* g = norm_gains + (size_t)i * 6 * D;
             tr_job(F, base, attn_wq + (size_t)i * D * D, D, D, D, g + 2 * D, nullptr, 0.04419417382415922f, WQ + (size_t)i * D * D, D, D, 0);
             tr_job(F, base, attn_wk + (size_t)i * D * D, D, D, D, mem_norm + (size_t)i * D, nullptr, 1.f, WK + (size_t)i * D * D, D, D, 0);
@@ -597,7 +617,7 @@
             tr_job(F, base, ffn_w_up + (size_t)i * D * DFF, DFF, D, DFF, g + 4 * D, nullptr, 1.f, WGU + (size_t)i * 2 * DFF * D, 128, 256, 128);
             tr_job(F, base, ffn_w_down + (size_t)i * DFF * D, D, DFF, D, nullptr, nullptr, 1.f, WDN + (size_t)i * D * DFF, D, D, 0);
         }
-        if (PH(0)) for (int j = 0; j < 2; ++j) {
+        if (PH(0)) REP(0) for (int j = 0; j < 2; ++j) {
             const float* g0p = norm_gains + (size_t)(2 * j) * 6 * D;
             const float* g0g = norm_gains + (size_t)(2 * j + 1) * 6 * D;
             for (int gq = 0; gq < 4; ++gq)
@@ -605,74 +625,74 @@
             tr_job(F, base, gmlp_w_in + (size_t)j * D * 2 * DG, 2 * DG, D, 2 * DG, g0g, nullptr, 1.f, WIN + (size_t)j * 2 * DG * D, 2 * DG, 2 * DG, 0);
             tr_job(F, base, gmlp_w_out + (size_t)j * DG * D, D, DG, D, nullptr, nullptr, 1.f, WOUT + (size_t)j * D * DG, D, D, 0);
         }
-        if (PH(1)) for (int i = (F.vcu * NTHREADS + F.tid) * 8; i < 2 * 8 * 128 * 128; i += GRID * NTHREADS * 8) { const f32x4 a = *(const f32x4*)(gmlp_w_s + i), b = *(const f32x4*)(gmlp_w_s + i + 4);
+        if (PH(1)) REP(1) for (int i = (F.vcu * NTHREADS + F.tid) * 8; i < 2 * 8 * 128 * 128; i += GRID * NTHREADS * 8) { const f32x4 a = *(const f32x4*)(gmlp_w_s + i), b = *(const f32x4*)(gmlp_w_s + i + 4);
             u32x4 w; w.x = cvt_pk_bf16(a[0], a[1]); w.y = cvt_pk_bf16(a[2], a[3]); w.z = cvt_pk_bf16(b[0], b[1]); w.w = cvt_pk_bf16(b[2], b[3]); *(u32x4*)(WSB + i) = w; }
-        if (PH(1)) for (int r = gw; r < MM; r += NGW) { const float* src = r < NPROMPT_MEM ? mem_prompt + (size_t)r * D : mem_sample + (size_t)(r - NPROMPT_MEM) * D; norm_row_to_bf16(src, nullptr, MEMBN + (size_t)r * D, F.lane); }
-        if (PH(1)) for (int r = gw; r < M; r += NGW) { const float* src = r < NPROMPT_ROWS ? x_prompt + (size_t)r * D : x_sample + (size_t)(r - NPROMPT_ROWS) * D; norm_row_to_bf16(src, X + (size_t)r * D, XB + (size_t)r * D, F.lane); }
+        if (PH(1)) REP(1) for (int r = gw; r < MM; r += NGW) { const float* src = r < NPROMPT_MEM ? mem_prompt + (size_t)r * D : mem_sample + (size_t)(r - NPROMPT_MEM) * D; row_to_bf16<true>(src, MEMBN + (size_t)r * D, nullptr, F.lane); }
+        if (PH(1)) REP(1) for (int r = gw; r < M; r += NGW) { const float* src = r < NPROMPT_ROWS ? x_prompt + (size_t)r * D : x_sample + (size_t)(r - NPROMPT_ROWS) * D; row_to_bf16<false>(src, XB + (size_t)r * D, RINV + r, F.lane); }
     }
     GRID_BAR();
-    if (PH(2)) {
+    if (PH(2)) REP(2) {
         MapReg<MM / BM, (4 * D) / BM, BM> mp; mp.A = (const char*)MEMBN; mp.B = (const char*)WK; mp.astep = MK_STEP; mp.bstep = MK_STEP;
-        EpiPlain<false> E{KMAT, 4 * D, nullptr};
-        gemm_phase<EpiPlain<false>, MapReg<MM / BM, (4 * D) / BM, BM>, false>(lds, mp, E, D, D, D);
-    }
-    if (PH(2)) {
+        EpiPlain<false> E{KMAT, 4 * D, nullptr, nullptr};
+        gemm_phase<EpiPlain<false>, MapReg<MM / BM, (4 * D) / BM, BM>, MK_ALIGN>(lds, mp, E, D, D, D);
+    }
+    if (PH(2)) REP(2) {
         MapReg<(4 * D) / BM, MM / BM, BM> mp; mp.A = (const char*)WV; mp.B = (const char*)MEMBN; mp.astep = MK_STEP; mp.bstep = MK_STEP;
-        EpiPlain<false> E{VT, MM, nullptr};
-        gemm_phase<EpiPlain<false>, MapReg<(4 * D) / BM, MM / BM, BM>, false>(lds, mp, E, D, D, D);
+        EpiPlain<false> E{VT, MM, nullptr, nullptr};
+        gemm_phase<EpiPlain<false>, MapReg<(4 * D) / BM, MM / BM, BM>, MK_ALIGN>(lds, mp, E, D, D, D);
     }
     GRID_BAR();
 
     for (int layer = 0; layer < DEPTH; ++layer) {
         if ((layer & 1) == 0) {
-            if (PH(3)) pool_pre(make_frame(lds), XB, DA);
+            if (PH(3)) REP(3) pool_pre(make_frame(lds), XB, RINV, DA);
             GRID_BAR();
-            if (PH(4)) {   MapPool mp; mp.A = (const char*)DA; mp.B = (const char*)(WPOOL + (size_t)(layer >> 1) * 4 * 512 * 512);
-                EpiPlain<true> E{HB, D, SSP};
-                gemm_phase<EpiPlain<true>, MapPool, false>(lds, mp, E, 512, D, 512); }
+            if (PH(4)) REP(4) {   MapPool mp; mp.A = (const char*)DA; mp.B = (const char*)(WPOOL + (size_t)(layer >> 1) * 4 * 512 * 512);
+                EpiPlain<true> E{HB, D, SSP, nullptr};
+                gemm_phase<EpiPlain<true>, MapPool, MK_ALIGN>(lds, mp, E, 512, D, 512); }
             GRID_BAR();
         } else {
-            if (PH(5)) {   MapReg<M / BM, (2 * DG) / BM, BM> mp; mp.A = (const char*)XB; mp.B = (const char*)(WIN + (size_t)(layer >> 1) * 2 * DG * D); mp.astep = MK_STEP; mp.bstep = MK_STEP;
-                EpiGeluUV E{UB, VB, VST};
-                gemm_phase<EpiGeluUV, MapReg<M / BM, (2 * DG) / BM, BM>, false>(lds, mp, E, D, D, D); }
+            if (PH(5)) REP(5) {   MapReg<M / BM, (2 * DG) / BM, BM> mp; mp.A = (const char*)XB; mp.B = (const char*)(WIN + (size_t)(layer >> 1) * 2 * DG * D); mp.astep = MK_STEP; mp.bstep = MK_STEP;
+                EpiGeluUV E{UB, VB, VST, RINV};
+                gemm_phase<EpiGeluUV, MapReg<M / BM, (2 * DG) / BM, BM>, MK_ALIGN>(lds, mp, E, D, D, D); }
             GRID_BAR();
-            if (PH(6)) { const int j = layer >> 1; spatial_phase(make_frame(lds), UB, VB, VST, WSB + (size_t)j * 8 * 128 * 128, gmlp_b_s + (size_t)j * 8 * 128, gmlp_ln_g + (size_t)j * DG, gmlp_ln_b + (size_t)j * DG, GATED); }
+            if (PH(6)) REP(6) { const int j = layer >> 1; spatial_phase(make_frame(lds), UB, VB, VST, WSB + (size_t)j * 8 * 128 * 128, gmlp_b_s + (size_t)j * 8 * 128, gmlp_ln_g + (size_t)j * DG, gmlp_ln_b + (size_t)j * DG, GATED); }
             GRID_BAR();
-            if (PH(7)) {   MapReg<M / BM, D / BM, BM> mp; mp.A = (const char*)GATED; mp.B = (const char*)(WOUT + (size_t)(layer >> 1) * D * DG); mp.astep = MK_STEP; mp.bstep = MK_STEP;
-                EpiPlain<true> E{HB, D, SSP};
-                gemm_phase<EpiPlain<true>, MapReg<M / BM, D / BM, BM>, false>(lds, mp, E, DG, DG, DG); }
+            if (PH(7)) REP(7) {   MapReg<M / BM, D / BM, BM> mp; mp.A = (const char*)GATED; mp.B = (const char*)(WOUT + (size_t)(layer >> 1) * D * DG); mp.astep = MK_STEP; mp.bstep = MK_STEP;
+                EpiPlain<true> E{HB, D, SSP, nullptr};
+                gemm_phase<EpiPlain<true>, MapReg<M / BM, D / BM, BM>, MK_ALIGN>(lds, mp, E, DG, DG, DG); }
             GRID_BAR();
         }
-        if (PH(8)) row_pass<true>(make_frame(lds), X, HB, SSP, norm_gains + ((size_t)layer * 6 + 1) * D, XB);
+        if (PH(8)) row_pass<false>(make_frame(lds), XB, HB, SSP, norm_gains + ((size_t)layer * 6 + 1) * D, RINV, nullptr);
         GRID_BAR();
-        if (PH(9)) {   MapReg<M / BM, D / BM, BM> mp; mp.A = (const char*)XB; mp.B = (const char*)(WQ + (size_t)layer * D * D); mp.astep = MK_STEP; mp.bstep = MK_STEP;
-            EpiPlain<false> E{QB, D, nullptr};
-            gemm_phase<EpiPlain<false>, MapReg<M / BM, D / BM, BM>, false>(lds, mp, E, D, D, D); }
+        if (PH(9)) REP(9) {   MapReg<M / BM, D / BM, BM> mp; mp.A = (const char*)XB; mp.B = (const char*)(WQ + (size_t)layer * D * D); mp.astep = MK_STEP; mp.bstep = MK_STEP;
+            EpiPlain<false, true> E{QB, D, nullptr, RINV};
+            gemm_phase<EpiPlain<false, true>, MapReg<M / BM, D / BM, BM>, MK_ALIGN>(lds, mp, E, D, D, D); }
         GRID_BAR();
-        if (PH(10)) {   MapS mp; mp.Q = (const char*)QB; mp.Kl = (const char*)(KMAT + (size_t)layer * D);
+        if (PH(10)) REP(10) {   MapS mp; mp.Q = (const char*)QB; mp.Kl = (const char*)(KMAT + (size_t)layer * D);
             EpiSoftmax E{PT, RSP};
             gemm_phase<EpiSoftmax, MapS, true>(lds, mp, E, HD, D, 4 * D); }
         GRID_BAR();
-        if (PH(11)) {   MapPV mp; mp.P = (const char*)PT; mp.Vl = (const char*)(VT + (size_t)layer * D * MM);
+        if (PH(11)) REP(11) {   MapPV mp; mp.P = (const char*)PT; mp.Vl = (const char*)(VT + (size_t)layer * D * MM);
             EpiPV E{OB, RSP};
-            gemm_phase<EpiPV, MapPV, false>(lds, mp, E, NMEM, 1024, MM); }
+            gemm_phase<EpiPV, MapPV, MK_ALIGN>(lds, mp, E, NMEM, 1024, MM); }
         GRID_BAR();
-        if (PH(12)) {   MapReg<M / BM, D / BM, BM> mp; mp.A = (const char*)OB; mp.B = (const char*)(WO + (size_t)layer * D * D); mp.astep = MK_STEP; mp.bstep = MK_STEP;
-            EpiPlain<true> E{HB, D, SSP};
-            gemm_phase<EpiPlain<true>, MapReg<M / BM, D / BM, BM>, false>(lds, mp, E, D, D, D); }
+        if (PH(12)) REP(12) {   MapReg<M / BM, D / BM, BM> mp; mp.A = (const char*)OB; mp.B = (const char*)(WO + (size_t)layer * D * D); mp.astep = MK_STEP; mp.bstep = MK_STEP;
+            EpiPlain<true> E{HB, D, SSP, nullptr};
+            gemm_phase<EpiPlain<true>, MapReg<M / BM, D / BM, BM>, MK_ALIGN>(lds, mp, E, D, D, D); }
         GRID_BAR();
-        if (PH(8)) row_pass<true>(make_frame(lds), X, HB, SSP, norm_gains + ((size_t)layer * 6 + 3) * D, XB);
+        if (PH(8)) row_pass<false>(make_frame(lds), XB, HB, SSP, norm_gains + ((size_t)layer * 6 + 3) * D, RINV, nullptr);
         GRID_BAR();
-        if (PH(13)) {   MapReg<M / BM, (2 * DFF) / BM, 128> mp; mp.A = (const char*)XB; mp.B = (const char*)(WGU + (size_t)layer * 2 * DFF * D); mp.astep = MK_STEP; mp.bstep = MK_STEP;
-            EpiSwiglu E{HF};
-            gemm_phase<EpiSwiglu, MapReg<M / BM, (2 * DFF) / BM, 128>, false>(lds, mp, E, D, D, D); }
+        if (PH(13)) REP(13) {   MapReg<M / BM, (2 * DFF) / BM, 128> mp; mp.A = (const char*)XB; mp.B = (const char*)(WGU + (size_t)layer * 2 * DFF * D); mp.astep = MK_STEP; mp.bstep = MK_STEP;
+            EpiSwiglu E{HF, RINV};
+            gemm_phase<EpiSwiglu, MapReg<M / BM, (2 * DFF) / BM, 128>, MK_ALIGN>(lds, mp, E, D, D, D); }
         GRID_BAR();
-        if (PH(14)) {   MapReg<M / BM, D / BM, BM> mp; mp.A = (const char*)HF; mp.B = (const char*)(WDN + (size_t)layer * D * DFF); mp.astep = (size_t)BM * DFF * 2; mp.bstep = (size_t)BM * DFF * 2;
-            EpiPlain<true> E{HB, D, SSP};
-            gemm_phase<EpiPlain<true>, MapReg<M / BM, D / BM, BM>, false>(lds, mp, E, DFF, DFF, DFF); }
+        if (PH(14)) REP(14) {   MapReg<M / BM, D / BM, BM> mp; mp.A = (const char*)HF; mp.B = (const char*)(WDN + (size_t)layer * D * DFF); mp.astep = (size_t)BM * DFF * 2; mp.bstep = (size_t)BM * DFF * 2;
+            EpiPlain<true> E{HB, D, SSP, nullptr};
+            gemm_phase<EpiPlain<true>, MapReg<M / BM, D / BM, BM>, MK_ALIGN>(lds, mp, E, DFF, DFF, DFF); }
         GRID_BAR();
-        if (layer < DEPTH - 1) { if (PH(8)) row_pass<true>(make_frame(lds), X, HB, SSP, norm_gains + ((size_t)layer * 6 + 5) * D, XB); GRID_BAR(); }
-        else if (PH(15)) row_pass<false>(make_frame(lds), X, HB, SSP, norm_gains + ((size_t)layer * 6 + 5) * D, XB);
+        if (layer < DEPTH - 1) { if (PH(8)) row_pass<false>(make_frame(lds), XB, HB, SSP, norm_gains + ((size_t)layer * 6 + 5) * D, RINV, nullptr); GRID_BAR(); }
+        else if (PH(15)) row_pass<true>(make_frame(lds), XB, HB, SSP, norm_gains + ((size_t)layer * 6 + 5) * D, nullptr, X);
     }
 }
 }
```

Result: faster. 10.37 ms (-3.9%).
